# Kernel tuning notes

Hardware: AMD Instinct MI355X
Metric: run time of the kernel (lower is better)

The kernel has to match this reference:

```python
"""Hybrid diffusion / flow-matching backbone: DEPTH layers over a context prefix plus latent tokens.

Inputs: x (BATCH, SEQ, D_MODEL) noisy latent tokens on a GRID_W-wide grid; c (BATCH, D_MODEL)
conditioning vector; ctx (BATCH, CTX_LEN, D_MODEL) context tokens; c_ctx (D_MODEL,) learned
context modulation vector; per-layer weights stacked on a leading DEPTH axis.
Output: (BATCH, SEQ, D_MODEL) final RMS-normalised latent stream.

Per layer (same weights for context and latent tokens):
  h += 1/2 * gate1 * SwiGLU_1(adaLN(RMSNorm(h)))
  h += gate2 * W_out( sum_b sigmoid(g_b) * W_branch_b(mixer_b) )   over three parallel mixers
  h += 1/2 * gate3 * SwiGLU_2(adaLN(RMSNorm(h)))
"""
import jax
import jax.numpy as jnp
from jax import lax

D_MODEL = 2048
BATCH = 4
SEQ = 4096
DEPTH = 2

GRID_W = 64
CTX_LEN = 256
D_FF = 5632
N_MOD = 9
EPS = 1e-6
ROPE_BASE = 10000.0
BLOCK = 128

CONV_WIDTH = 1024
CONV_K = 3

MLA_HEADS = 8
MLA_Q_LORA = 512
MLA_KV_LORA = 256
MLA_NOPE = 128
MLA_ROPE = 64
MLA_V = 128
MLA_SCALE = (MLA_NOPE + MLA_ROPE) ** -0.5

GQA_HEADS = 8
GQA_KV_HEADS = 2
GQA_GROUP = GQA_HEADS // GQA_KV_HEADS
GQA_HEAD_DIM = 128
GQA_SCALE = GQA_HEAD_DIM ** -0.5
WINDOW = 128

N_BRANCH = 3
COLS_CONV = 3 * CONV_WIDTH
COLS_MLA = MLA_Q_LORA + MLA_KV_LORA + MLA_ROPE
COLS_GQA = (GQA_HEADS + 2 * GQA_KV_HEADS) * GQA_HEAD_DIM
COLS_GATE = N_BRANCH * D_MODEL
IN_COLS = COLS_CONV + COLS_MLA + COLS_GQA + COLS_GATE
IN_SPLITS = [COLS_CONV, COLS_CONV + COLS_MLA, COLS_CONV + COLS_MLA + COLS_GQA]


def rmsnorm(x, g):
    xf = x.astype(jnp.float32)
    y = xf * lax.rsqrt(jnp.mean(xf * xf, axis=-1, keepdims=True) + EPS)
    return (y * g.astype(jnp.float32)).astype(x.dtype)


def modulate(x, shift, scale):
    return x * (1 + scale) + shift


def swiglu(x, w_gu, w_down):
    g, u = jnp.split(x @ w_gu, 2, axis=-1)
    return (jax.nn.silu(g) * u) @ w_down


def rope_1d(x, pos, dim):
    inv = ROPE_BASE ** (-jnp.arange(0, dim, 2, dtype=jnp.float32) / dim)
    ang = pos.astype(jnp.float32)[:, None] * inv[None, :]
    cos = jnp.cos(ang)[:, None, :].astype(x.dtype)
    sin = jnp.sin(ang)[:, None, :].astype(x.dtype)
    x1, x2 = jnp.split(x, 2, axis=-1)
    return jnp.concatenate([x1 * cos - x2 * sin, x1 * sin + x2 * cos], axis=-1)


def rope_2d(x, row, col):
    half = x.shape[-1] // 2
    return jnp.concatenate([rope_1d(x[..., :half], row, half),
                            rope_1d(x[..., half:], col, half)], axis=-1)


def short_conv(u, w):
    s = u.shape[1]
    half = CONV_K // 2
    up = jnp.pad(u, ((0, 0), (half, half), (0, 0)))
    return sum(up[:, k:k + s] * w[k] for k in range(CONV_K))


def gated_short_conv(p, w_conv):
    gb, gc, v = jnp.split(p, 3, axis=-1)
    return gb * short_conv(gc * v, w_conv)


def mla_project(p, q_norm, w_qb, kv_norm, w_kvb):
    b, s = p.shape[:2]
    cq, ckv, k_rope = jnp.split(p, [MLA_Q_LORA, MLA_Q_LORA + MLA_KV_LORA], axis=-1)
    q = (rmsnorm(cq, q_norm) @ w_qb).reshape(b, s, MLA_HEADS, MLA_NOPE + MLA_ROPE)
    kv = (rmsnorm(ckv, kv_norm) @ w_kvb).reshape(b, s, MLA_HEADS, MLA_NOPE + MLA_V)
    return q[..., :MLA_NOPE], q[..., MLA_NOPE:], kv[..., :MLA_NOPE], k_rope, kv[..., MLA_NOPE:]


def mla_core(qn, qr, kn, kr, v):
    s = (jnp.einsum("bqhd,bkhd->bhqk", qn, kn)
         + jnp.einsum("bqhd,bkd->bhqk", qr, kr)).astype(jnp.float32) * MLA_SCALE
    pr = jax.nn.softmax(s, axis=-1).astype(v.dtype)
    return jnp.einsum("bhqk,bkhd->bqhd", pr, v)


def mla_latent(qn, qr, kn, kr, v):
    b, s = qn.shape[:2]
    nblk = s // BLOCK

    def to_blocks(t):
        return jnp.moveaxis(t.reshape(b, nblk, BLOCK, *t.shape[2:]), 1, 0)

    out = lax.map(lambda qb: mla_core(qb[0], qb[1], kn, kr, v), (to_blocks(qn), to_blocks(qr)))
    return jnp.moveaxis(out, 0, 1).reshape(b, s, MLA_HEADS * MLA_V)


def gqa_project(p):
    b, s = p.shape[:2]
    q, k, v = jnp.split(p, [GQA_HEADS * GQA_HEAD_DIM, (GQA_HEADS + GQA_KV_HEADS) * GQA_HEAD_DIM], axis=-1)
    return (q.reshape(b, s, GQA_HEADS, GQA_HEAD_DIM),
            k.reshape(b, s, GQA_KV_HEADS, GQA_HEAD_DIM),
            v.reshape(b, s, GQA_KV_HEADS, GQA_HEAD_DIM))


def sink_logits(sink, shape):
    return jnp.broadcast_to(sink.astype(jnp.float32).reshape(GQA_KV_HEADS, GQA_GROUP, 1, 1), shape)


def window_attend(q, k, v, ck, cv, sink):
    b, s = q.shape[:2]
    nblk = s // BLOCK
    qb = q.reshape(b, nblk, BLOCK, GQA_KV_HEADS, GQA_GROUP, GQA_HEAD_DIM)

    def band(t):
        tp = jnp.pad(t, ((0, 0), (BLOCK, BLOCK), (0, 0), (0, 0)))
        tp = tp.reshape(b, nblk + 2, BLOCK, GQA_KV_HEADS, GQA_HEAD_DIM)
        return jnp.concatenate([tp[:, :-2], tp[:, 1:-1], tp[:, 2:]], axis=2)

    kb, vb = band(k), band(v)
    blk = jnp.arange(nblk)[:, None, None]
    qi = blk * BLOCK + jnp.arange(BLOCK)[None, :, None]
    kj = (blk - 1) * BLOCK + jnp.arange(3 * BLOCK)[None, None, :]
    valid = (jnp.abs(kj - qi) <= WINDOW) & (kj >= 0) & (kj < s)
    s_loc = jnp.einsum("bnqkgd,bnpkd->bnkgqp", qb, kb).astype(jnp.float32) * GQA_SCALE
    s_loc = jnp.where(valid[None, :, None, None], s_loc, -jnp.inf)
    s_ctx = jnp.einsum("bnqkgd,bpkd->bnkgqp", qb, ck).astype(jnp.float32) * GQA_SCALE
    s_snk = sink_logits(sink, s_loc.shape[:-1] + (1,))
    pr = jax.nn.softmax(jnp.concatenate([s_loc, s_ctx, s_snk], axis=-1), axis=-1).astype(v.dtype)
    n_loc = 3 * BLOCK
    o = (jnp.einsum("bnkgqp,bnpkd->bnqkgd", pr[..., :n_loc], vb)
         + jnp.einsum("bnkgqp,bpkd->bnqkgd", pr[..., n_loc:n_loc + ck.shape[1]], cv))
    return o.reshape(b, s, GQA_HEADS * GQA_HEAD_DIM)


def ctx_window_attend(cq, ck, cv, sink):
    b, n = cq.shape[:2]
    qg = cq.reshape(b, n, GQA_KV_HEADS, GQA_GROUP, GQA_HEAD_DIM)
    sc = jnp.einsum("bqkgd,bpkd->bkgqp", qg, ck).astype(jnp.float32) * GQA_SCALE
    s_snk = sink_logits(sink, sc.shape[:-1] + (1,))
    pr = jax.nn.softmax(jnp.concatenate([sc, s_snk], axis=-1), axis=-1)[..., :n].astype(cv.dtype)
    o = jnp.einsum("bkgqp,bpkd->bqkgd", pr, cv)
    return o.reshape(b, n, GQA_HEADS * GQA_HEAD_DIM)


def merge_branches(y_conv, y_mla, y_gqa, p_gate, w_bc, w_bm, w_bg, w_out):
    g_c, g_m, g_g = jnp.split(p_gate, N_BRANCH, axis=-1)
    merged = (jax.nn.sigmoid(g_c) * (y_conv @ w_bc)
              + jax.nn.sigmoid(g_m) * (y_mla @ w_bm)
              + jax.nn.sigmoid(g_g) * (y_gqa @ w_bg))
    return merged @ w_out


def token_mixing(px, pc, row, col, conv_w, mla_q_norm, mla_w_qb, mla_kv_norm, mla_w_kvb,
                 gqa_sink, w_bc, w_bm, w_bg, w_out, with_ctx):
    x_conv, x_mla, x_gqa, x_gate = jnp.split(px, IN_SPLITS, axis=-1)
    c_conv, c_mla, c_gqa, c_gate = jnp.split(pc, IN_SPLITS, axis=-1)

    ya_x = gated_short_conv(x_conv, conv_w)

    qn, qr, kn, kr, v = mla_project(x_mla, mla_q_norm, mla_w_qb, mla_kv_norm, mla_w_kvb)
    qr = rope_2d(qr, row, col)
    kr = rope_2d(kr[:, :, None, :], row, col)[:, :, 0, :]
    cqn, cqr, ckn, ckr, cv = mla_project(c_mla, mla_q_norm, mla_w_qb, mla_kv_norm, mla_w_kvb)
    yb_x = mla_latent(qn, qr,
                      jnp.concatenate([kn, ckn], axis=1),
                      jnp.concatenate([kr, ckr], axis=1),
                      jnp.concatenate([v, cv], axis=1))

    q, k, vg = gqa_project(x_gqa)
    q, k = rope_2d(q, row, col), rope_2d(k, row, col)
    cq, ck, cvg = gqa_project(c_gqa)
    yc_x = window_attend(q, k, vg, ck, cvg, gqa_sink)

    out_x = merge_branches(ya_x, yb_x, yc_x, x_gate, w_bc, w_bm, w_bg, w_out)
    if not with_ctx:
        return out_x, None

    b, n = pc.shape[:2]
    ya_c = gated_short_conv(c_conv, conv_w)
    yb_c = mla_core(cqn, cqr, ckn, ckr, cv).reshape(b, n, MLA_HEADS * MLA_V)
    yc_c = ctx_window_attend(cq, ck, cvg, gqa_sink)
    out_c = merge_branches(ya_c, yb_c, yc_c, c_gate, w_bc, w_bm, w_bg, w_out)
    return out_x, out_c


def setup_inputs(seed: int = 0) -> dict:
    key = jax.random.key(seed)
    ks = jax.random.split(key, 25)

    def nrm(i, shape, scale):
        return jax.random.normal(ks[i], shape, jnp.float32) * scale

    def gain(i, shape):
        return 1.0 + nrm(i, shape, 0.01)

    L, D = DEPTH, D_MODEL
    return {
        "x": nrm(0, (BATCH, SEQ, D), 1.0),
        "c": nrm(1, (BATCH, D), 1.0),
        "ctx": nrm(2, (BATCH, CTX_LEN, D), 1.0),
        "c_ctx": nrm(3, (D,), 1.0),
        "ada_w": nrm(4, (L, D, N_MOD * D), 0.5 * D ** -0.5),
        "ada_b": nrm(5, (L, N_MOD * D), 0.01),
        "ffn1_norm": gain(6, (L, D)),
        "ffn1_w_gu": nrm(7, (L, D, 2 * D_FF), D ** -0.5),
        "ffn1_w_down": nrm(8, (L, D_FF, D), D_FF ** -0.5),
        "mix_norm": gain(9, (L, D)),
        "w_in": nrm(10, (L, D, IN_COLS), D ** -0.5),
        "conv_w": nrm(11, (L, CONV_K, CONV_WIDTH), CONV_K ** -0.5),
        "mla_q_norm": gain(12, (L, MLA_Q_LORA)),
        "mla_w_qb": nrm(13, (L, MLA_Q_LORA, MLA_HEADS * (MLA_NOPE + MLA_ROPE)), MLA_Q_LORA ** -0.5),
        "mla_kv_norm": gain(14, (L, MLA_KV_LORA)),
        "mla_w_kvb": nrm(15, (L, MLA_KV_LORA, MLA_HEADS * (MLA_NOPE + MLA_V)), MLA_KV_LORA ** -0.5),
        "gqa_sink": nrm(16, (L, GQA_HEADS), 0.5),
        "w_branch_conv": nrm(17, (L, CONV_WIDTH, D), CONV_WIDTH ** -0.5),
        "w_branch_mla": nrm(18, (L, MLA_HEADS * MLA_V, D), (MLA_HEADS * MLA_V) ** -0.5),
        "w_branch_gqa": nrm(19, (L, GQA_HEADS * GQA_HEAD_DIM, D), (GQA_HEADS * GQA_HEAD_DIM) ** -0.5),
        "w_out": nrm(20, (L, D, D), D ** -0.5),
        "ffn2_norm": gain(21, (L, D)),
        "ffn2_w_gu": nrm(22, (L, D, 2 * D_FF), D ** -0.5),
        "ffn2_w_down": nrm(23, (L, D_FF, D), D_FF ** -0.5),
        "final_norm": gain(24, (D,)),
    }


def reference(x, c, ctx, c_ctx, ada_w, ada_b, ffn1_norm, ffn1_w_gu, ffn1_w_down, mix_norm, w_in,
              conv_w, mla_q_norm, mla_w_qb, mla_kv_norm, mla_w_kvb, gqa_sink, w_branch_conv,
              w_branch_mla, w_branch_gqa, w_out, ffn2_norm, ffn2_w_gu, ffn2_w_down, final_norm):
    seq = x.shape[1]
    n_rows = seq // GRID_W
    row = jnp.repeat(jnp.arange(n_rows, dtype=jnp.int32), GRID_W)
    col = jnp.tile(jnp.arange(GRID_W, dtype=jnp.int32), n_rows)

    silu_c = jax.nn.silu(c)
    silu_cc = jax.nn.silu(c_ctx)[None, :]
    hx, hc = x, ctx
    for l in range(DEPTH):
        with_ctx = l < DEPTH - 1
        mx = [m[:, None, :] for m in jnp.split(silu_c @ ada_w[l] + ada_b[l], N_MOD, axis=-1)]
        mc = [m[:, None, :] for m in jnp.split(silu_cc @ ada_w[l] + ada_b[l], N_MOD, axis=-1)]

        hx = hx + 0.5 * mx[2] * swiglu(modulate(rmsnorm(hx, ffn1_norm[l]), mx[0], mx[1]),
                                       ffn1_w_gu[l], ffn1_w_down[l])
        hc = hc + 0.5 * mc[2] * swiglu(modulate(rmsnorm(hc, ffn1_norm[l]), mc[0], mc[1]),
                                       ffn1_w_gu[l], ffn1_w_down[l])

        px = modulate(rmsnorm(hx, mix_norm[l]), mx[3], mx[4]) @ w_in[l]
        pc = modulate(rmsnorm(hc, mix_norm[l]), mc[3], mc[4]) @ w_in[l]
        yx, yc = token_mixing(px, pc, row, col, conv_w[l], mla_q_norm[l], mla_w_qb[l],
                              mla_kv_norm[l], mla_w_kvb[l], gqa_sink[l], w_branch_conv[l],
                              w_branch_mla[l], w_branch_gqa[l], w_out[l], with_ctx)
        hx = hx + mx[5] * yx

        hx = hx + 0.5 * mx[8] * swiglu(modulate(rmsnorm(hx, ffn2_norm[l]), mx[6], mx[7]),
                                       ffn2_w_gu[l], ffn2_w_down[l])
        if with_ctx:
            hc = hc + mc[5] * yc
            hc = hc + 0.5 * mc[8] * swiglu(modulate(rmsnorm(hc, ffn2_norm[l]), mc[6], mc[7]),
                                           ffn2_w_gu[l], ffn2_w_down[l])
    return rmsnorm(hx, final_norm)
```

## Files before the change

### kernel.hip

```cpp
#include <hip/hip_runtime.h>
#include <cstdio>
#include <cstdint>

#ifndef MK_ONE_LAUNCH
#define MK_ONE_LAUNCH 1
#endif

#define LAS __attribute__((address_space(3)))
#define GAS __attribute__((address_space(1)))
typedef unsigned short bf16_t;
typedef short bf16x8 __attribute__((ext_vector_type(8)));
typedef short s16x4 __attribute__((ext_vector_type(4)));
typedef float f32x4 __attribute__((ext_vector_type(4)));
typedef float f32x2 __attribute__((ext_vector_type(2)));
typedef float f32x16 __attribute__((ext_vector_type(16)));
typedef unsigned u32x4 __attribute__((ext_vector_type(4)));
typedef unsigned u32x2 __attribute__((ext_vector_type(2)));

constexpr int DM = 2048, NBATCH = 4, SEQ = 4096, TL = NBATCH * SEQ, CTXL = 256, TC = NBATCH * CTXL, TT = TL + TC;
constexpr int FF = 5632, NMOD = 9, MODW = NMOD * DM;
constexpr int INC = 11584, INP = 11776;
constexpr int OFF_MLA = 3072, OFF_GQA = 3904, OFF_GATE = 5440;
constexpr float EPS = 1e-6f;
constexpr float LOG2E = 1.4426950408889634f;

constexpr size_t MiB = 1u << 20;
constexpr size_t WS_CTL = 0, CTL_ZERO_BYTES = 1 * MiB;
constexpr size_t WS_MOD = 1 * MiB;
constexpr size_t WS_ROPE = WS_MOD + 768 * 1024;
constexpr size_t WS_SSQ = 2 * MiB;
constexpr size_t WS_W = 4 * MiB;
constexpr size_t W_GU1 = WS_W, W_D1 = W_GU1 + 44 * MiB, W_IN = W_D1 + 22 * MiB, W_QB = W_IN + 46 * MiB, W_KVB = W_QB + 2 * MiB,
                 W_BR = W_KVB + 2 * MiB, W_OUT = W_BR + 12 * MiB, W_GU2 = W_OUT + 8 * MiB, W_D2 = W_GU2 + 44 * MiB, W_END = W_D2 + 22 * MiB;
constexpr size_t WS_H = 208 * MiB;
constexpr size_t WS_XN = WS_H + 136 * MiB;
constexpr size_t WS_BIG = WS_XN + 68 * MiB;
constexpr size_t WS_PCONV = WS_BIG, WS_PMLA = WS_PCONV + 102 * MiB, WS_PGQA = WS_PMLA + 34 * MiB, WS_PGATE = WS_PGQA + 51 * MiB;
constexpr size_t WS_QMLA = WS_PGATE + 204 * MiB + 1 * MiB;
constexpr size_t WS_KMLA = WS_QMLA + 52 * MiB;
constexpr size_t WS_VMLA = WS_KMLA + 52 * MiB;
constexpr size_t WS_W2 = WS_VMLA + 36 * MiB;
constexpr size_t W2_SHIFT = WS_W2 - WS_W;
constexpr size_t WS_PART = WS_W2 + 204 * MiB;
constexpr size_t WS_END = WS_PART + 32 * MiB;
static_assert(W_END <= WS_H, "weights overlap h");
static_assert(WS_END <= 1200ull * MiB, "workspace too large");

constexpr int CW_TMO = 0, CW_BAR = 4096, CW_FILL = 8192;

constexpr int RING_BYTES = 131072, LDSCTL_OFF = 143360, MISC_OFF = LDSCTL_OFF + 320, LDS_BYTES = 147456;
constexpr int NWAVES = 8;

#define LDS_WAIT() asm volatile("s_waitcnt lgkmcnt(0)" ::: "memory")
#define VM_WAIT() asm volatile("s_waitcnt vmcnt(0)" ::: "memory")
__device__ __forceinline__ unsigned f2bf(float f) { unsigned u = __builtin_bit_cast(unsigned, f); return (u + 0x7fffu + ((u >> 16) & 1u)) >> 16; }
__device__ __forceinline__ unsigned pk2(float lo, float hi) { return f2bf(lo) | (f2bf(hi) << 16); }
__device__ __forceinline__ unsigned cvt_pk_bf16(float lo, float hi) { unsigned r; asm volatile("v_cvt_pk_bf16_f32 %0, %1, %2" : "=v"(r) : "v"(lo), "v"(hi)); return r; }
__device__ __forceinline__ float bf2f(unsigned short b) { return __builtin_bit_cast(float, (unsigned)b << 16); }
__device__ __forceinline__ float bflo(unsigned w) { return __builtin_bit_cast(float, w << 16); }
__device__ __forceinline__ float bfhi(unsigned w) { return __builtin_bit_cast(float, w & 0xffff0000u); }
__device__ __forceinline__ float shflx(float v, int o, int lane) { return __builtin_bit_cast(float, __builtin_amdgcn_ds_bpermute((lane ^ o) << 2, __builtin_bit_cast(int, v))); }
__device__ __forceinline__ float wave_sum(float v, int lane) {
#pragma unroll
    for (int o = 1; o < 64; o <<= 1) v += shflx(v, o, lane);
    return v;
}
__device__ __forceinline__ float silu_f(float x) { return x * __builtin_amdgcn_rcpf(1.0f + __builtin_amdgcn_exp2f(-x * LOG2E)); }
__device__ __forceinline__ float sigmoid_f(float x) { return __builtin_amdgcn_rcpf(1.0f + __builtin_amdgcn_exp2f(-x * LOG2E)); }

namespace pg8 {
constexpr int BM = 256, BK = 64, HALF = 128, HTB = HALF * BK * 2, STAGE_BYTES = 8 * HTB, NXCD = 8, WGM = 4;
__host__ __device__ __forceinline__ int lds_byte(int r, int c) { const int st = (r >> 4) * 2 + (c >> 5), rr = r & 15, cc = c & 31, ob = rr * 64 + cc * 2; return st * 1024 + (ob ^ (((ob >> 9) & 1) << 5)); }
__host__ __device__ __forceinline__ void stage_rc(int b, int& R, int& C) { const int st = b / 1024, sb = b % 1024, swz = sb ^ (((sb >> 9) & 1) << 5); R = (st >> 1) * 16 + swz / 64; C = (st & 1) * 32 + (swz % 64) / 2; }
__host__ __device__ __forceinline__ int perm32(int rho) { const int n = rho >> 4, i = rho & 15; return 8 * (i >> 2) + 4 * n + (i & 3); }

struct Unit { int pm, pn, z, k0, nt; };
struct Gemm { const bf16_t* A; const bf16_t* Bt; int lda, ldb, K; size_t zA, zB; };

struct StaticOrder {
    int nM, nN, nwg, G, c, ntk;
    __device__ void init(int nM_, int nN_, int G_, int c_, int K_) { nM = nM_; nN = nN_; nwg = nM * nN; G = G_; c = c_; ntk = K_ / BK; }
    __device__ bool tile(int i, Unit& u) const {
        const long L = (long)i * G + c; if (L >= nwg) return false;
        int wgid = (int)L; { const int q = nwg / NXCD, r = nwg % NXCD, xcd = wgid % NXCD, off = wgid / NXCD; wgid = (xcd < r ? xcd * (q + 1) : r * (q + 1) + (xcd - r) * q) + off; }
        const int nig = WGM * nN, gid = wgid / nig, fm = gid * WGM, gsz = (nM - fm) < WGM ? (nM - fm) : WGM;
        u.pm = fm + ((wgid % nig) % gsz); u.pn = (wgid % nig) / gsz; u.z = 0; u.k0 = 0; u.nt = ntk; return true;
    }
    __device__ bool next(int i, Unit& u) const { return tile(i, u); }
};
struct SplitOrder : StaticOrder {
    int ks;
    __device__ bool next(int i, Unit& u) const {
        const long L = (long)i * G + c;
        if (L < nwg) return tile(i, u);
        const int j = (int)(L - nwg); const int per = nN * (ks > 0 ? ks : 1), r = j % per, kz = r % (ks > 0 ? ks : 1), nts = ntk / (ks > 0 ? ks : 1);
        Unit t; t.pm = 64 + j / per; t.pn = r / (ks > 0 ? ks : 1); t.z = kz; t.nt = nts; t.k0 = kz * nts * BK; u = t;
        return ks > 0 && j < 4 * per;
    }
};
struct WinOrder : StaticOrder {
    bool trim;
    __device__ bool next(int i, Unit& u) const {
        if (!trim) return tile(i, u);
        const long L = (long)i * G + c;
        if (L < nwg) return tile(i, u);
        const int j = (int)(L - nwg); const int t = j % 6;
        Unit w; w.pm = 64 + j / 6; w.pn = t < 4 ? 12 + t : 16 + t; w.z = 0; w.k0 = 0; w.nt = ntk; u = w; return j < 24;
    }
};
struct MergeOrder : StaticOrder {
    __device__ bool next(int i, Unit& u) const { if (!tile(i / 3, u)) return false; u.z = i % 3; return true; }
};

template <class Epi, class Sched, bool ALIGN_EPI>
__device__ __forceinline__ void gemm_phase(LAS unsigned char* lds, const Gemm g, const Sched& S, const Epi& E) {
    int tid = threadIdx.x; asm volatile("" : "+v"(tid));
    const int wid = __builtin_amdgcn_readfirstlane(tid >> 6), lane = tid & 63, wr = wid >> 2, wc = wid & 3, fr = lane & 15, fq = lane >> 4;
    unsigned voffA[2], voffB[2];
#pragma unroll
    for (int i = 0; i < 2; ++i) { int R, C; stage_rc(tid * 16 + i * 8192, R, C); const int Rb = Epi::PERM ? ((R & ~31) + perm32(R & 31)) : R;
        voffA[i] = (unsigned)(R * g.lda + C) * 2u; voffB[i] = (unsigned)(Rb * g.ldb + C) * 2u; }
    const size_t kstep = (size_t)(BK * 2);
    const size_t hstepA = (size_t)HALF * g.lda * 2, hstepB = (size_t)HALF * g.ldb * 2;
    const size_t tstepA = 2 * hstepA, tstepB = 2 * hstepB;
    const unsigned ldsw = (unsigned)wid * 1024u;
    const int aoff = lds_byte(wr * 64 + fr, fq * 8), boff = lds_byte(wc * 32 + fr, fq * 8);
#define PG8_UA(u) ((const char*)g.A + (size_t)(u).pm * tstepA + (size_t)(u).z * g.zA + (size_t)(u).k0 * 2)
#define PG8_UB(u) ((const char*)g.Bt + (size_t)(u).pn * tstepB + (size_t)(u).z * g.zB + (size_t)(u).k0 * 2)
#define PG8_SA(b, h) (((b) * 2 + (h)) * HTB)
#define PG8_SB(b, h) ((4 + (b) * 2 + (h)) * HTB)
#define PG8_STAGE(bufoff, gbase, voff) do { _Pragma("unroll") for (int _i = 0; _i < 2; ++_i) \
        __builtin_amdgcn_global_load_lds((const unsigned*)((const char*)(gbase) + (voff)[_i]), (LAS unsigned*)(lds + (bufoff) + ldsw + _i * 8192), 16, 0, 0); } while (0)
#define PG8_LDA(dst, b, h) do { _Pragma("unroll") for (int m = 0; m < 4; ++m) _Pragma("unroll") for (int k = 0; k < 2; ++k) dst[m][k] = *(const LAS bf16x8*)(lds + PG8_SA(b, h) + aoff + m * 2048 + k * 1024); } while (0)
#define PG8_LDB(dst, b, h) do { _Pragma("unroll") for (int n = 0; n < 2; ++n) _Pragma("unroll") for (int k = 0; k < 2; ++k) dst[n][k] = *(const LAS bf16x8*)(lds + PG8_SB(b, h) + boff + n * 2048 + k * 1024); } while (0)
#define PG8_MMA(ai, bj, At, Bt) do { __builtin_amdgcn_s_setprio(1); _Pragma("unroll") for (int m = 0; m < 4; ++m) _Pragma("unroll") for (int n = 0; n < 2; ++n) _Pragma("unroll") for (int k = 0; k < 2; ++k) \
        acc[ai][bj][m][n] = __builtin_amdgcn_mfma_f32_16x16x32_bf16(Bt[n][k], At[m][k], acc[ai][bj][m][n], 0, 0, 0); __builtin_amdgcn_s_setprio(0); } while (0)
#define PG8_WAIT_V(n) asm volatile("s_waitcnt vmcnt(" #n ")" ::: "memory")
#define PG8_WAIT_L(n) asm volatile("s_waitcnt lgkmcnt(" #n ")" ::: "memory")
#define PG8_BAR __builtin_amdgcn_s_barrier()
#define PG8_SCHED __builtin_amdgcn_sched_barrier(0)
    Unit cur, nxt; int ui = 0;
    if (!S.next(0, cur)) return;
    f32x4 acc[2][2][4][2];
#pragma unroll
    for (int a = 0; a < 2; ++a)
#pragma unroll
        for (int b = 0; b < 2; ++b)
#pragma unroll
            for (int m = 0; m < 4; ++m)
#pragma unroll
                for (int n = 0; n < 2; ++n) acc[a][b][m][n] = (f32x4){0.f, 0.f, 0.f, 0.f};
    bf16x8 At[4][2], B0[2][2], B1[2][2];
    const char* cA = PG8_UA(cur); const char* cB = PG8_UB(cur);
    PG8_STAGE(PG8_SB(0, 0), cB, voffB); PG8_STAGE(PG8_SB(0, 1), cB + hstepB, voffB); PG8_STAGE(PG8_SA(0, 0), cA, voffA); PG8_STAGE(PG8_SA(0, 1), cA + hstepA, voffA);
    if (wr == 1) PG8_BAR;
    PG8_WAIT_V(2); PG8_BAR;
    PG8_STAGE(PG8_SB(1, 0), cB + kstep, voffB); PG8_STAGE(PG8_SA(1, 0), cA + kstep, voffA); PG8_STAGE(PG8_SB(1, 1), cB + hstepB + kstep, voffB);
    PG8_WAIT_V(6); PG8_BAR;
    for (;;) {
        const bool has_next = S.next(ui + 1, nxt);
        const char* nA = has_next ? PG8_UA(nxt) : cA; const char* nB = has_next ? PG8_UB(nxt) : cB;
        int nt = __builtin_amdgcn_readfirstlane(cur.nt); asm volatile("" : "+s"(nt));
#pragma nounroll
        for (int t = 0; t < nt; t += 2) {
            const bool last = (t == nt - 2);
            const char* a1 = cA + (size_t)(t + 1) * kstep;
            const char* a2 = last ? nA : cA + (size_t)(t + 2) * kstep; const char* b2 = last ? nB : cB + (size_t)(t + 2) * kstep;
            const char* a3 = a2 + kstep; const char* b3 = b2 + kstep;
            PG8_LDB(B0, 0, 0); PG8_LDB(B1, 0, 1); PG8_SCHED; PG8_LDA(At, 0, 0); PG8_STAGE(PG8_SA(1, 1), a1 + hstepA, voffA);
            PG8_WAIT_V(8); PG8_WAIT_L(0); PG8_BAR; PG8_MMA(0, 0, At, B0); PG8_MMA(0, 1, At, B1); PG8_BAR; PG8_SCHED;
            PG8_LDA(At, 0, 1); PG8_STAGE(PG8_SB(0, 0), b2, voffB); PG8_STAGE(PG8_SB(0, 1), b2 + hstepB, voffB); PG8_STAGE(PG8_SA(0, 0), a2, voffA);
            PG8_WAIT_V(8); PG8_WAIT_L(0); PG8_BAR; PG8_MMA(1, 0, At, B0); PG8_MMA(1, 1, At, B1); PG8_BAR; PG8_SCHED;
            PG8_LDB(B0, 1, 0); PG8_LDB(B1, 1, 1); PG8_SCHED; PG8_LDA(At, 1, 0); PG8_STAGE(PG8_SA(0, 1), a2 + hstepA, voffA);
            PG8_WAIT_V(8); PG8_WAIT_L(0); PG8_BAR; PG8_MMA(0, 0, At, B0); PG8_MMA(0, 1, At, B1); PG8_BAR; PG8_SCHED;
            PG8_LDA(At, 1, 1); PG8_STAGE(PG8_SB(1, 0), b3, voffB); PG8_STAGE(PG8_SB(1, 1), b3 + hstepB, voffB); PG8_STAGE(PG8_SA(1, 0), a3, voffA);
            PG8_WAIT_V(8); PG8_WAIT_L(0); PG8_BAR; PG8_MMA(1, 0, At, B0); PG8_MMA(1, 1, At, B1); PG8_BAR; PG8_SCHED;
        }
        if constexpr (ALIGN_EPI) { if (wr == 0) PG8_BAR; }
        { int fr_ = fr, fq_ = fq; asm volatile("" : "+v"(fr_), "+v"(fq_));
          E(acc, cur, wr, wc, fr_, fq_); }
        if (!has_next) break;
        if (!(Epi::KEEP && cur.z < 2)) {
#pragma unroll
        for (int a = 0; a < 2; ++a)
#pragma unroll
            for (int b = 0; b < 2; ++b)
#pragma unroll
                for (int m = 0; m < 4; ++m)
#pragma unroll
                    for (int n = 0; n < 2; ++n) acc[a][b][m][n] = (f32x4){0.f, 0.f, 0.f, 0.f};
        }
        cur = nxt; cA = nA; cB = nB; ++ui;
        if constexpr (ALIGN_EPI) { if (wr == 1) PG8_BAR; }
    }
    PG8_WAIT_V(0);
    if constexpr (!ALIGN_EPI) { if (wr == 0) PG8_BAR; }
    PG8_BAR;
#undef PG8_UA
#undef PG8_UB
#undef PG8_SA
#undef PG8_SB
#undef PG8_STAGE
#undef PG8_LDA
#undef PG8_LDB
#undef PG8_MMA
#undef PG8_WAIT_V
#undef PG8_WAIT_L
#undef PG8_BAR
#undef PG8_SCHED
}

typedef f32x4 (&AccRef)[2][2][4][2];

__device__ __forceinline__ void store8(bf16_t* p, f32x4 v0, f32x4 v1) {
    u32x4 w; w.x = cvt_pk_bf16(v0[0], v0[1]); w.y = cvt_pk_bf16(v0[2], v0[3]); w.z = cvt_pk_bf16(v1[0], v1[1]); w.w = cvt_pk_bf16(v1[2], v1[3]);
    *(u32x4*)p = w;
}
__device__ __forceinline__ void store4(bf16_t* p, f32x4 v) { u32x2 w; w.x = cvt_pk_bf16(v[0], v[1]); w.y = cvt_pk_bf16(v[2], v[3]); *(u32x2*)p = w; }

struct EpiSwiGLU {
    static constexpr bool PERM = true, KEEP = false;
    bf16_t* O;
    __device__ __forceinline__ void operator()(AccRef acc, const Unit& u, int wr, int wc, int fr, int fq) const {
        const int row0 = u.pm * BM + wr * 64 + fr, col0 = u.pn * 128 + wc * 32 + 8 * fq;
#pragma unroll
        for (int ai = 0; ai < 2; ++ai)
#pragma unroll
            for (int m = 0; m < 4; ++m) {
                f32x4 h0, h1;
#pragma unroll
                for (int e = 0; e < 4; ++e) { h0[e] = silu_f(acc[ai][0][m][0][e]) * acc[ai][1][m][0][e]; h1[e] = silu_f(acc[ai][0][m][1][e]) * acc[ai][1][m][1][e]; }
                store8(O + (size_t)(row0 + ai * HALF + m * 16) * FF + col0, h0, h1);
            }
    }
};

struct EpiResid {
    static constexpr bool PERM = false, KEEP = false;
    const float* base_lat; const float* base_ctx; float* out; const float* modl; int midx; float coef;
    float* part;
    __device__ __forceinline__ void operator()(AccRef acc, const Unit& u, int wr, int wc, int fr, int fq) const {
        const bool split = part != nullptr && u.pm >= 64;
        const int mrow = u.pm < 64 ? (u.pm >> 4) : 4;
        const float* mp = modl + (size_t)mrow * MODW + midx * DM;
        const unsigned long long slab = (unsigned long long)part + ((size_t)u.z * TC + (size_t)(u.pm - 64) * BM) * DM * 4;
        const unsigned long long ba = split ? slab : (unsigned long long)base_lat + (size_t)u.pm * BM * DM * 4;
        const unsigned long long oa = split ? slab : (unsigned long long)out + (size_t)u.pm * BM * DM * 4;
        const float* bp = (const float*)(const GAS float*)ba; float* op = (float*)(GAS float*)oa;
        const int odd = fr & 1;
        const int colo = u.pn * BM + wc * 32 + 4 * fq;
        const int col0 = colo + 16 * odd;
        f32x4 gv[2][2];
#pragma unroll
        for (int bj = 0; bj < 2; ++bj)
#pragma unroll
            for (int n = 0; n < 2; ++n) { gv[bj][n] = *(const f32x4*)(mp + colo + bj * HALF + n * 16) * coef; if (split) gv[bj][n] = (f32x4){1.f, 1.f, 1.f, 1.f}; }
#pragma unroll
        for (int ai = 0; ai < 2; ++ai) {
            f32x4 b[4][2][2];
#pragma unroll
            for (int m = 0; m < 4; ++m) { const size_t off = (size_t)(ai * HALF + wr * 64 + m * 16 + (fr & ~1)) * DM + col0;
#pragma unroll
                for (int bj = 0; bj < 2; ++bj)
#pragma unroll
                    for (int pr = 0; pr < 2; ++pr) { b[m][bj][pr] = (f32x4){0.f, 0.f, 0.f, 0.f}; if (!split) b[m][bj][pr] = *(const f32x4*)(bp + off + (size_t)pr * DM + bj * HALF); } }
            asm volatile("" ::: "memory");
#pragma unroll
            for (int m = 0; m < 4; ++m) { const size_t off = (size_t)(ai * HALF + wr * 64 + m * 16 + (fr & ~1)) * DM + col0;
#pragma unroll
                for (int bj = 0; bj < 2; ++bj) {
                    const f32x4 a0 = gv[bj][0] * acc[ai][bj][m][0], a1 = gv[bj][1] * acc[ai][bj][m][1];
                    f32x4 t;
#pragma unroll
                    for (int e = 0; e < 4; ++e) { const float sv = odd ? a0[e] : a1[e];
                        t[e] = __builtin_bit_cast(float, __builtin_amdgcn_mov_dpp(__builtin_bit_cast(int, sv), 0xB1, 0xF, 0xF, true)); }
                    f32x4 p0, p1;
#pragma unroll
                    for (int e = 0; e < 4; ++e) { p0[e] = odd ? t[e] : a0[e]; p1[e] = odd ? a1[e] : t[e]; }
                    *(f32x4*)(op + off + bj * HALF) = b[m][bj][0] + p0;
                    *(f32x4*)(op + off + (size_t)DM + bj * HALF) = b[m][bj][1] + p1; } }
            asm volatile("" ::: "memory");
        }
    }
};

struct EpiWin {
    static constexpr bool PERM = true, KEEP = false;
    bf16_t *pconv, *pmla, *pgqa, *pgate; float* ssq; const float* cos64; const float* sin64;
    __device__ __forceinline__ void plain(AccRef acc, bf16_t* O, int ldc, int colt, const Unit& u, int wr, int wc, int fr, int fq) const {
        const int row0 = u.pm * BM + wr * 64 + fr, col0 = colt + wc * 32 + 8 * fq;
#pragma unroll
        for (int ai = 0; ai < 2; ++ai)
#pragma unroll
            for (int m = 0; m < 4; ++m) { bf16_t* rowp = O + (size_t)(row0 + ai * HALF + m * 16) * ldc + col0;
#pragma unroll
                for (int bj = 0; bj < 2; ++bj) store8(rowp + bj * HALF, acc[ai][bj][m][0], acc[ai][bj][m][1]); }
    }
    __device__ __forceinline__ void operator()(AccRef acc, const Unit& u, int wr, int wc, int fr, int fq) const {
        const int pn = u.pn;
        if (pn < 12) { plain(acc, pconv, 3072, pn * 256, u, wr, wc, fr, fq); }
        else if (pn < 16) {
            plain(acc, pmla, 1024, (pn - 12) * 256, u, wr, wc, fr, fq);
            if (pn < 15) {
#pragma unroll
                for (int ai = 0; ai < 2; ++ai)
#pragma unroll
                    for (int m = 0; m < 4; ++m) { float s = 0.f;
#pragma unroll
                        for (int bj = 0; bj < 2; ++bj)
#pragma unroll
                            for (int n = 0; n < 2; ++n) { const f32x4 x = acc[ai][bj][m][n]; s += (x[0] * x[0] + x[1] * x[1]) + (x[2] * x[2] + x[3] * x[3]); }
                        s += shflx(s, 16, fr + 16 * fq); s += shflx(s, 32, fr + 16 * fq);
                        if (fq == 0) ssq[(size_t)(u.pm * BM + ai * HALF + wr * 64 + m * 16 + fr) * 16 + (pn - 12) * 4 + wc] = s; }
            }
        }
        else if (pn < 21) {
            const bool lat = u.pm < 64; const bool rowtype = wc < 2;
            const int i0 = 16 * (wc & 1) + 4 * fq, d1base = rowtype ? (16 * wc + 4 * fq) : (16 * wc + 4 * fq + 32);
            const int rpos = (4 * u.pm + 2 * 0 + wr) & 63;
#pragma unroll
            for (int ai = 0; ai < 2; ++ai)
#pragma unroll
                for (int m = 0; m < 4; ++m) {
                    f32x4 cs = (f32x4){1.f, 1.f, 1.f, 1.f}, sn = (f32x4){0.f, 0.f, 0.f, 0.f};
                    if (lat) { const int pos = rowtype ? ((rpos + 2 * ai) & 63) : (16 * m + fr); cs = *(const f32x4*)(cos64 + pos * 32 + i0); sn = *(const f32x4*)(sin64 + pos * 32 + i0); }
                    bf16_t* rowp = pgqa + (size_t)(u.pm * BM + ai * HALF + wr * 64 + m * 16 + fr) * 1536 + (2 * (pn - 16)) * 128 + d1base;
#pragma unroll
                    for (int bj = 0; bj < 2; ++bj) { const f32x4 x1 = acc[ai][bj][m][0], x2 = acc[ai][bj][m][1];
                        store4(rowp + bj * 128, x1 * cs - x2 * sn); store4(rowp + bj * 128 + 32, x1 * sn + x2 * cs); }
                }
        }
        else if (pn == 21) { plain(acc, pgqa, 1536, 1280, u, wr, wc, fr, fq); }
        else {
            const int row0 = u.pm * BM + wr * 64 + fr, col0 = (pn - 22) * 256 + wc * 32 + 8 * fq;
#pragma unroll
            for (int ai = 0; ai < 2; ++ai)
#pragma unroll
                for (int m = 0; m < 4; ++m) { bf16_t* rowp = pgate + (size_t)(row0 + ai * HALF + m * 16) * 6144 + col0;
#pragma unroll
                    for (int bj = 0; bj < 2; ++bj) { f32x4 a, b;
#pragma unroll
                        for (int e = 0; e < 4; ++e) { a[e] = sigmoid_f(acc[ai][bj][m][0][e]); b[e] = sigmoid_f(acc[ai][bj][m][1][e]); }
                        store8(rowp + bj * HALF, a, b); } }
        }
    }
};

struct EpiMlaQ {
    static constexpr bool PERM = true, KEEP = false;
    bf16_t* Q; const float* ssq; const float* cos32; const float* sin32;
    __device__ __forceinline__ void operator()(AccRef acc, const Unit& u, int wr, int wc, int fr, int fq) const {
        const int pn = u.pn; const bool lat = u.pm < 64;
        const int rpos = (4 * u.pm + wr) & 63;
        float rq[2][4];
#pragma unroll
        for (int ai = 0; ai < 2; ++ai)
#pragma unroll
            for (int m = 0; m < 4; ++m) { const int row = u.pm * BM + ai * HALF + wr * 64 + m * 16 + fr;
                const f32x4 s0 = *(const f32x4*)(ssq + (size_t)row * 16), s1 = *(const f32x4*)(ssq + (size_t)row * 16 + 4);
                rq[ai][m] = __builtin_amdgcn_rsqf(((s0[0] + s0[1]) + (s0[2] + s0[3]) + (s1[0] + s1[1]) + (s1[2] + s1[3])) * (1.0f / 512.0f) + EPS); }
        if (pn < 4) {
#pragma unroll
            for (int ai = 0; ai < 2; ++ai)
#pragma unroll
                for (int m = 0; m < 4; ++m) { const int row = u.pm * BM + ai * HALF + wr * 64 + m * 16 + fr;
#pragma unroll
                    for (int bj = 0; bj < 2; ++bj) store8(Q + (size_t)row * 1536 + (2 * pn + bj) * 192 + wc * 32 + 8 * fq, acc[ai][bj][m][0] * rq[ai][m], acc[ai][bj][m][1] * rq[ai][m]); }
        } else {
            const bool rowtype = (wc & 1) == 0; const int d1base = rowtype ? 4 * fq : 32 + 4 * fq;
#pragma unroll
            for (int ai = 0; ai < 2; ++ai) {
                f32x4 cs[4], sn[4];
#pragma unroll
                for (int m = 0; m < 4; ++m) { cs[m] = (f32x4){1.f, 1.f, 1.f, 1.f}; sn[m] = (f32x4){0.f, 0.f, 0.f, 0.f};
                    if (lat) { const int pos = rowtype ? ((rpos + 2 * ai) & 63) : (16 * m + fr); cs[m] = *(const f32x4*)(cos32 + pos * 16 + 4 * fq); sn[m] = *(const f32x4*)(sin32 + pos * 16 + 4 * fq); } }
#pragma unroll
                for (int m = 0; m < 4; ++m) { const int row = u.pm * BM + ai * HALF + wr * 64 + m * 16 + fr;
#pragma unroll
                    for (int bj = 0; bj < 2; ++bj) { const int head = 2 * (2 * (pn - 4) + bj) + (wc >> 1);
                        const f32x4 x1 = acc[ai][bj][m][0] * rq[ai][m], x2 = acc[ai][bj][m][1] * rq[ai][m];
                        bf16_t* p = Q + (size_t)row * 1536 + head * 192 + 128 + d1base;
                        store4(p, x1 * cs[m] - x2 * sn[m]); store4(p + 16, x1 * sn[m] + x2 * cs[m]); } }
            }
        }
    }
};
struct EpiMlaKV {
    static constexpr bool PERM = true, KEEP = false;
    bf16_t* KM; bf16_t* VM; const float* ssq;
    __device__ __forceinline__ void operator()(AccRef acc, const Unit& u, int wr, int wc, int fr, int fq) const {
        const int h = u.pn;
        float rk[2][4];
#pragma unroll
        for (int ai = 0; ai < 2; ++ai)
#pragma unroll
            for (int m = 0; m < 4; ++m) { const int row = u.pm * BM + ai * HALF + wr * 64 + m * 16 + fr;
                const f32x4 s0 = *(const f32x4*)(ssq + (size_t)row * 16 + 8);
                rk[ai][m] = __builtin_amdgcn_rsqf(((s0[0] + s0[1]) + (s0[2] + s0[3])) * (1.0f / 256.0f) + EPS); }
#pragma unroll
        for (int ai = 0; ai < 2; ++ai)
#pragma unroll
            for (int m = 0; m < 4; ++m) { const int row = u.pm * BM + ai * HALF + wr * 64 + m * 16 + fr;
                store8(KM + (size_t)row * 1536 + h * 192 + wc * 32 + 8 * fq, acc[ai][0][m][0] * rk[ai][m], acc[ai][0][m][1] * rk[ai][m]);
                store8(VM + (size_t)row * 1024 + h * 128 + wc * 32 + 8 * fq, acc[ai][1][m][0] * rk[ai][m], acc[ai][1][m][1] * rk[ai][m]); }
    }
};
struct EpiMerge {
    static constexpr bool PERM = true, KEEP = true;
    const bf16_t* gate; bf16_t* O;
    __device__ __forceinline__ static f32x4 gclamp(unsigned lo, unsigned hi) { f32x4 g = (f32x4){bflo(lo), bfhi(lo), bflo(hi), bfhi(hi)};
#pragma unroll
        for (int e = 0; e < 4; ++e) g[e] = fmaxf(g[e], 1e-4f);
        return g; }
    __device__ __forceinline__ void operator()(AccRef acc, const Unit& u, int wr, int wc, int fr, int fq) const {
        const int col0 = u.pn * BM + wc * 32 + 8 * fq;
#pragma unroll
        for (int ai = 0; ai < 2; ++ai)
#pragma unroll
            for (int mh = 0; mh < 2; ++mh) {
                u32x4 ga[2][2], gb[2][2];
#pragma unroll
                for (int mm = 0; mm < 2; ++mm) { const int m = mh * 2 + mm; const size_t row = (size_t)(u.pm * BM + ai * HALF + wr * 64 + m * 16 + fr);
#pragma unroll
                    for (int bj = 0; bj < 2; ++bj) { const bf16_t* gp = gate + row * 6144 + u.z * 2048 + col0 + bj * HALF; ga[mm][bj] = *(const u32x4*)gp; gb[mm][bj] = ga[mm][bj]; if (u.z < 2) gb[mm][bj] = *(const u32x4*)(gp + 2048); } }
                asm volatile("" ::: "memory");
#pragma unroll
                for (int mm = 0; mm < 2; ++mm) { const int m = mh * 2 + mm; const size_t row = (size_t)(u.pm * BM + ai * HALF + wr * 64 + m * 16 + fr);
#pragma unroll
                    for (int bj = 0; bj < 2; ++bj) {
                        const f32x4 a0 = gclamp(ga[mm][bj].x, ga[mm][bj].y), a1 = gclamp(ga[mm][bj].z, ga[mm][bj].w);
                        if (u.z < 2) {
                            const f32x4 b0 = gclamp(gb[mm][bj].x, gb[mm][bj].y), b1 = gclamp(gb[mm][bj].z, gb[mm][bj].w);
#pragma unroll
                            for (int e = 0; e < 4; ++e) { acc[ai][bj][m][0][e] *= a0[e] * __builtin_amdgcn_rcpf(b0[e]); acc[ai][bj][m][1][e] *= a1[e] * __builtin_amdgcn_rcpf(b1[e]); }
                        } else store8(O + row * DM + col0 + bj * HALF, acc[ai][bj][m][0] * a0, acc[ai][bj][m][1] * a1);
                    } }
                asm volatile("" ::: "memory");
            }
    }
};
}

namespace att {
constexpr int NW = 8, QBLK = 32, KVBLK = 64;
constexpr int SHM_V = KVBLK * 128 * 2;
#define SBAR() __builtin_amdgcn_sched_barrier(0)
__device__ __forceinline__ int crow(int r, int hi) { return (r & 3) + 8 * (r >> 2) + 4 * hi; }
__device__ __forceinline__ bf16x8 ld8(const bf16_t* p) { return *reinterpret_cast<const bf16x8*>(p); }

template <int DQK> struct SM {
    static constexpr float SCALE = DQK == 192 ? 0.07216878364870322f : 0.08838834764831845f;
    static constexpr float C = SCALE * LOG2E;
    static constexpr float THRS = 8.f / SCALE;
    __device__ static __forceinline__ void partialSM(f32x16& p0, f32x16& p1, float& m_reg, float& mn, float& alpha) {
        float pmax = p0[0];
#pragma unroll
        for (int r = 1; r < 16; ++r) pmax = fmaxf(pmax, p0[r]);
#pragma unroll
        for (int r = 0; r < 16; ++r) pmax = fmaxf(pmax, p1[r]);
        { auto rr = __builtin_amdgcn_permlane32_swap(__float_as_uint(pmax), __float_as_uint(pmax), false, false);
          pmax = fmaxf(__uint_as_float(rr[0]), __uint_as_float(rr[1])); }
        if (__builtin_expect(__all(pmax - m_reg <= THRS), 1)) { mn = m_reg; alpha = 1.f; }
        else { mn = fmaxf(m_reg, pmax); alpha = __builtin_amdgcn_exp2f((m_reg - mn) * C); m_reg = mn; }
        const float mnC = -mn * C;
#pragma unroll
        for (int r = 0; r < 16; ++r) p0[r] = fmaf(p0[r], C, mnC);
#pragma unroll
        for (int r = 0; r < 16; ++r) p1[r] = fmaf(p1[r], C, mnC);
#pragma unroll
        for (int r = 0; r < 16; ++r) p0[r] = __builtin_amdgcn_exp2f(p0[r]);
    }
};
__device__ __forceinline__ void finishSM(f32x16& p0, f32x16& p1, float alpha, float& l_reg, bf16x8& pa0, bf16x8& pa1, bf16x8& pa2, bf16x8& pa3) {
#pragma unroll
    for (int r = 0; r < 16; ++r) p1[r] = __builtin_amdgcn_exp2f(p1[r]);
    float ps = 0;
#pragma unroll
    for (int r = 0; r < 16; ++r) ps += p0[r];
#pragma unroll
    for (int r = 0; r < 16; ++r) ps += p1[r];
    { auto rr = __builtin_amdgcn_permlane32_swap(__float_as_uint(ps), __float_as_uint(ps), false, false);
      ps = __uint_as_float(rr[0]) + __uint_as_float(rr[1]); }
    l_reg = l_reg * alpha + ps;
#define PK4(P, BASE, OUT) do { unsigned a0 = cvt_pk_bf16(P[BASE + 0], P[BASE + 1]), a1 = cvt_pk_bf16(P[BASE + 2], P[BASE + 3]);   \
    unsigned b0 = cvt_pk_bf16(P[BASE + 4], P[BASE + 5]), b1 = cvt_pk_bf16(P[BASE + 6], P[BASE + 7]);                              \
    auto r0 = __builtin_amdgcn_permlane32_swap(a0, b0, false, false); auto r1 = __builtin_amdgcn_permlane32_swap(a1, b1, false, false); \
    u32x4 w = {r0[0], r1[0], r0[1], r1[1]}; OUT = *reinterpret_cast<bf16x8*>(&w); } while (0)
    PK4(p0, 0, pa0); PK4(p0, 8, pa1); PK4(p1, 0, pa2); PK4(p1, 8, pa3);
#undef PK4
}
template <int DQK, int NREG> __device__ __forceinline__ void qkt(f32x16& p0, f32x16& p1, const char* Ks, const bf16x8* qr, const char* qst, int r32, int hi) {
    constexpr int RS = DQK * 2;
    p0 = f32x16{}; p1 = f32x16{};
#pragma unroll
    for (int d0 = 0; d0 < DQK / 16; ++d0) { const int cb = (d0 * 16 + hi * 8) * 2;
        const bf16x8 b0 = *reinterpret_cast<const bf16x8*>(Ks + r32 * RS + (cb ^ ((r32 & 7) << 4)));
        const bf16x8 b1 = *reinterpret_cast<const bf16x8*>(Ks + (32 + r32) * RS + (cb ^ ((r32 & 7) << 4)));
        const bf16x8 q = d0 < NREG ? qr[d0 < NREG ? d0 : 0] : *reinterpret_cast<const bf16x8*>(qst + (d0 - NREG) * 1024);
        p0 = __builtin_amdgcn_mfma_f32_32x32x16_bf16(b0, q, p0, 0, 0, 0);
        p1 = __builtin_amdgcn_mfma_f32_32x32x16_bf16(b1, q, p1, 0, 0, 0); }
}
__device__ __forceinline__ int v_st(int k, int c) { const int kk = (k & ~0xC) | ((k & 4) << 1) | ((k & 8) >> 1); return ((kk >> 3) * 4 + (c >> 5)) * 512 + ((kk & 7) * 32 + (c & 31)) * 2; }
__device__ __forceinline__ int v_rd_base(int lane) { return ((lane & 3) << 3) | (((lane >> 2) & 3) << 6) | (((lane >> 4) & 1) << 5) | (((lane >> 5) & 1) << 8); }
constexpr int v_rd_off(int d0, int ks, int half) { return d0 * 512 + ks * 4096 + half * 2048; }
template <int OFF> __device__ __forceinline__ s16x4 tr_read(int vb) {
    s16x4 r; asm volatile("ds_read_b64_tr_b16 %0, %1 offset:%2" : "=&v"(r) : "v"(vb), "i"(OFF) : "memory"); return r;
}
template <int D0> __device__ __forceinline__ void pv_one(f32x16& od, int vb, bf16x8 pa0, bf16x8 pa1, bf16x8 pa2, bf16x8 pa3) {
    const s16x4 l0 = tr_read<v_rd_off(D0, 0, 0)>(vb), h0 = tr_read<v_rd_off(D0, 0, 1)>(vb), l1 = tr_read<v_rd_off(D0, 1, 0)>(vb), h1 = tr_read<v_rd_off(D0, 1, 1)>(vb);
    const s16x4 l2 = tr_read<v_rd_off(D0, 2, 0)>(vb), h2 = tr_read<v_rd_off(D0, 2, 1)>(vb), l3 = tr_read<v_rd_off(D0, 3, 0)>(vb), h3 = tr_read<v_rd_off(D0, 3, 1)>(vb);
    asm volatile("s_waitcnt lgkmcnt(0)" ::: "memory"); SBAR();
#define PK(L, H) (bf16x8){L[0], L[1], L[2], L[3], H[0], H[1], H[2], H[3]}
    od = __builtin_amdgcn_mfma_f32_32x32x16_bf16(pa0, PK(l0, h0), od, 0, 0, 0);
    od = __builtin_amdgcn_mfma_f32_32x32x16_bf16(pa1, PK(l1, h1), od, 0, 0, 0);
    od = __builtin_amdgcn_mfma_f32_32x32x16_bf16(pa2, PK(l2, h2), od, 0, 0, 0);
    od = __builtin_amdgcn_mfma_f32_32x32x16_bf16(pa3, PK(l3, h3), od, 0, 0, 0);
#undef PK
}
__device__ __forceinline__ void pv_d0(f32x16* o, int vb, bf16x8 pa0, bf16x8 pa1, bf16x8 pa2, bf16x8 pa3) {
    pv_one<0>(o[0], vb, pa0, pa1, pa2, pa3); pv_one<1>(o[1], vb, pa0, pa1, pa2, pa3); pv_one<2>(o[2], vb, pa0, pa1, pa2, pa3); pv_one<3>(o[3], vb, pa0, pa1, pa2, pa3);
}

#ifndef ATT_NREGQ
#define ATT_NREGQ 12
#endif
template <int DQK, int LDQ, int LDK, int LDV, int LDO, bool WINDOW, bool SINK>
__device__ __forceinline__ void attn_unit(const bf16_t* __restrict__ Qb, const bf16_t* __restrict__ Kb, const bf16_t* __restrict__ Vb, bf16_t* __restrict__ Ob,
                                          int rowA0, int nA, int rowB0, int NT, int qpos0, int kposB0, float sinkl2, char* lds) {
    constexpr int RS = DQK * 2, SHM_K = KVBLK * DQK * 2, NKC = DQK / 64, ND0 = DQK / 16, NREG = ND0 > 8 ? ATT_NREGQ : ND0, GPR = DQK / 8;
    using S = SM<DQK>;
    int tid = threadIdx.x; asm volatile("" : "+v"(tid));
    const int wid = __builtin_amdgcn_readfirstlane(tid >> 6), lane = tid & 63, r32 = lane & 31, hi = lane >> 5;
    char* V_lds = lds; char* K_lds = lds + 2 * SHM_V;
    float* ws = (float*)(lds + 2 * SHM_V + 3 * SHM_K) + wid * 64; float* li_l = ws; float* al_l = ws + 32;
    float m_reg = -1e30f, l_reg = 0; f32x16 o[4] = {}; bf16x8 qr[NREG];
    const bf16_t* Qw = Qb + (long)(wid * QBLK + r32) * LDQ + hi * 8;
    char* qst = lds + 2 * SHM_V + 3 * SHM_K + NW * 64 * 4 + wid * ((ND0 - NREG) * 1024) + lane * 16;
#pragma unroll
    for (int d0 = 0; d0 < NREG; ++d0) qr[d0] = ld8(Qw + d0 * 16);
#pragma unroll
    for (int d0 = NREG; d0 < ND0; ++d0) *reinterpret_cast<bf16x8*>(qst + (d0 - NREG) * 1024) = ld8(Qw + d0 * 16);
    unsigned voffK[NKC], voffV[2];
#pragma unroll
    for (int i = 0; i < NKC; ++i) { const int G = (i * 8 + wid) * 64 + lane, r = G / GPR, gp = G - r * GPR, g = gp ^ (r & 7); voffK[i] = (unsigned)(r * LDK + g * 8) * 2u; }
#pragma unroll
    for (int i = 0; i < 2; ++i) { const int G = (i * 8 + wid) * 64 + lane, st = G >> 5, kk = (st >> 2) * 8 + ((G >> 2) & 7), c = (st & 3) * 32 + (G & 3) * 8;
        const int k = (kk & ~0xC) | ((kk & 4) << 1) | ((kk & 8) >> 1); voffV[i] = (unsigned)(k * LDV + c) * 2u; }
    const unsigned ldsw = (unsigned)wid * 1024u;
    LAS unsigned char* Kl = (LAS unsigned char*)K_lds; LAS unsigned char* Vl = (LAS unsigned char*)V_lds;
    const int vb0 = (int)(uintptr_t)V_lds + v_rd_base(lane);
#define KROW(t) ((t) < nA ? rowA0 + (t) * KVBLK : rowB0 + ((t) - nA) * KVBLK)
#define KDMA(t, slot) do { const char* kb_ = (const char*)(Kb + (long)KROW(t) * LDK); _Pragma("unroll") for (int i_ = 0; i_ < NKC; ++i_) \
        __builtin_amdgcn_global_load_lds((const unsigned*)(kb_ + voffK[i_]), (LAS unsigned*)(Kl + (slot) * SHM_K + ldsw + i_ * 8192), 16, 0, 0); } while (0)
#define VDMA(t, slot) do { const char* vb_ = (const char*)(Vb + (long)KROW(t) * LDV); _Pragma("unroll") for (int i_ = 0; i_ < 2; ++i_) \
        __builtin_amdgcn_global_load_lds((const unsigned*)(vb_ + voffV[i_]), (LAS unsigned*)(Vl + (slot) * SHM_V + ldsw + i_ * 8192), 16, 0, 0); } while (0)
#define RESC(a) do { if (__any((a) < 1.f)) { if (hi == 0) al_l[r32] = (a); asm volatile("s_waitcnt lgkmcnt(0)" ::: "memory"); \
    _Pragma("unroll") for (int d = 0; d < 4; ++d) _Pragma("unroll") for (int r = 0; r < 16; ++r) o[d][r] *= al_l[crow(r, hi)]; } } while (0)
#define MASK(P0, P1, t) do { if (WINDOW && (t) >= nA) { const int kj0_ = kposB0 + ((t) - nA) * KVBLK - (qpos0 + wid * QBLK + r32); \
    _Pragma("unroll") for (int r = 0; r < 16; ++r) { const int dk_ = kj0_ + crow(r, hi); if (dk_ > 128 || dk_ < -128) P0[r] = -INFINITY; if (dk_ + 32 > 128 || dk_ + 32 < -128) P1[r] = -INFINITY; } } } while (0)
#define LBAR() do { asm volatile("s_waitcnt lgkmcnt(0)" ::: "memory"); __builtin_amdgcn_s_barrier(); asm volatile("" ::: "memory"); } while (0)
#define STEP_END(more) do { if (more) { if (NKC == 3) asm volatile("s_waitcnt vmcnt(3)" ::: "memory"); else asm volatile("s_waitcnt vmcnt(2)" ::: "memory"); } else asm volatile("s_waitcnt vmcnt(0)" ::: "memory"); \
    LBAR(); { const int t_ = kcur; kcur = knext; knext = kfree; kfree = t_; } vsl ^= 1; } while (0)
#define STEP(j, C0, C1, mnC, alC, P0, P1, alP) do { const bool more_ = (j) + 2 < NT; VDMA(j, vsl); if (more_) KDMA((j) + 2, kfree); SBAR(); \
    qkt<DQK, NREG>(C0, C1, K_lds + kcur * SHM_K, qr, qst, r32, hi); MASK(C0, C1, j); \
    finishSM(P0, P1, alP, l_reg, pa0, pa1, pa2, pa3); SBAR(); \
    pv_d0(o, vb0 + (vsl ^ 1) * SHM_V, pa0, pa1, pa2, pa3); S::partialSM(C0, C1, m_reg, mnC, alC); \
    RESC(alC); STEP_END(more_); } while (0)
    f32x16 pA0, pA1, pB0, pB1; float mnA, mnB, alA, alB; bf16x8 pa0, pa1, pa2, pa3;
    int kcur = 0, knext = 1, kfree = 2, vsl = 0;
    KDMA(0, 0); KDMA(1, 1);
    asm volatile("s_waitcnt vmcnt(0)" ::: "memory"); LBAR();
    { const bool more_ = 2 < NT; VDMA(0, vsl); if (more_) KDMA(2, kfree); SBAR();
      qkt<DQK, NREG>(pA0, pA1, K_lds + kcur * SHM_K, qr, qst, r32, hi); MASK(pA0, pA1, 0); S::partialSM(pA0, pA1, m_reg, mnA, alA);
      STEP_END(more_); }
    for (int j = 1; j + 1 < NT; j += 2) {
        STEP(j, pB0, pB1, mnB, alB, pA0, pA1, alA);
        STEP(j + 1, pA0, pA1, mnA, alA, pB0, pB1, alB);
    }
    STEP(NT - 1, pB0, pB1, mnB, alB, pA0, pA1, alA);
    finishSM(pB0, pB1, alB, l_reg, pa0, pa1, pa2, pa3); SBAR();
    pv_d0(o, vb0 + (vsl ^ 1) * SHM_V, pa0, pa1, pa2, pa3);
    if (SINK) l_reg += __builtin_amdgcn_exp2f(sinkl2 - m_reg * S::C);
    if (hi == 0) li_l[r32] = l_reg; asm volatile("s_waitcnt lgkmcnt(0)" ::: "memory");
    float rli[16];
#pragma unroll
    for (int r = 0; r < 16; ++r) rli[r] = __builtin_amdgcn_rcpf(li_l[crow(r, hi)]);
    bf16_t* Ow = Ob + (long)(wid * QBLK) * LDO;
#pragma unroll
    for (int r = 0; r < 16; ++r) { const int orow = crow(r, hi);
#pragma unroll
        for (int d0 = 0; d0 < 4; ++d0) Ow[(long)orow * LDO + d0 * 32 + r32] = (bf16_t)f2bf(o[d0][r] * rli[r]); }
    __syncthreads();
#undef KROW
#undef KDMA
#undef VDMA
#undef RESC
#undef MASK
#undef STEP
#undef STEP_END
#undef LBAR
}
#undef SBAR
}

#define XB_TMO      128
#define XB_XCNT(j)  (256  + 64 * (j))
#define XB_XSUB(j)  (1280 + 64 * (j))
#define XB_XGEN(j)  (2304 + 64 * (j))
#define XB_TOP      3328
#define XB_TOPGEN   3392
#define XCD_BAR_WORDS 3456
#define XB_SPIN_CAP (1u << 18)
__device__ __forceinline__ unsigned xb_ld(unsigned* p)              { return __hip_atomic_load(p, __ATOMIC_RELAXED, __HIP_MEMORY_SCOPE_AGENT); }
__device__ __forceinline__ unsigned xb_add(unsigned* p, unsigned v) { return __hip_atomic_fetch_add(p, v, __ATOMIC_RELAXED, __HIP_MEMORY_SCOPE_AGENT); }
__device__ __forceinline__ unsigned xb_xcc_id() { return (unsigned)__builtin_amdgcn_s_getreg((3 << 11) | 20) & 0xFu; }
#define XB_SPIN(cond, bar) do { unsigned _sp = 0; while (cond) { __builtin_amdgcn_s_sleep(1); \
    if ((++_sp & 255u) == 0u) { if (xb_ld(&(bar)[XB_TMO])) break; if (_sp > XB_SPIN_CAP) { atomicAdd(&(bar)[XB_TMO], 1u); break; } } } } while (0)
struct XcdBarrier { unsigned* bar; unsigned x; volatile LAS unsigned* st; };
__device__ __forceinline__ XcdBarrier xcd_barrier_post(unsigned* bar, volatile LAS unsigned* st) {
    XcdBarrier b; b.bar = bar; b.x = xb_xcc_id(); b.st = st;
    if (threadIdx.x == 0) (void)xb_add(&bar[XB_XCNT(b.x)], 1u);
    return b;
}
__device__ __forceinline__ void xcd_barrier_complete(unsigned* bar, unsigned x, unsigned& nloc, unsigned& nx) {
    const unsigned G = gridDim.x * gridDim.y * gridDim.z;
    unsigned sum, cnt, mine, sp = 0u;
    for (;;) {
        sum = 0u; cnt = 0u; mine = 0u;
#pragma unroll
        for (unsigned j = 0; j < 16; ++j) { const unsigned c = xb_ld(&bar[XB_XCNT(j)]); sum += c; cnt += (c > 0u) ? 1u : 0u; mine = (j == x) ? c : mine; }
        if (sum == G) break;
        __builtin_amdgcn_s_sleep(1);
        if ((++sp & 255u) == 0u) { if (xb_ld(&bar[XB_TMO])) break; if (sp > XB_SPIN_CAP) { atomicAdd(&bar[XB_TMO], 1u); break; } }
    }
    nloc = mine > 0u ? mine : 1u; nx = cnt > 0u ? cnt : 1u;
}
__device__ __forceinline__ void xcd_barrier_census(const XcdBarrier& b) {
    if (threadIdx.x == 0) { unsigned nloc, nx; xcd_barrier_complete(b.bar, b.x, nloc, nx); b.st[0] = nloc; b.st[1] = nx; }
    __syncthreads();
}
__device__ __forceinline__ void xcd_barrier(const XcdBarrier& b) {
    asm volatile("s_waitcnt vmcnt(0)" ::: "memory");
    __syncthreads();
    if (threadIdx.x == 0) {
        unsigned* bar = b.bar;
        __builtin_amdgcn_s_waitcnt(0);
        unsigned nloc = b.st[0], nx = b.st[1];
        if (nloc == 0u) { nloc = 1u; nx = 1u; }
        const unsigned old = xb_add(&bar[XB_XSUB(b.x)], 1u);
        const unsigned gen = old / nloc;
        if (old + 1u == (gen + 1u) * nloc) {
            __builtin_amdgcn_fence(__ATOMIC_RELEASE, "agent");
            asm volatile("s_waitcnt vmcnt(0)" ::: "memory");
            const unsigned og = xb_add(&bar[XB_TOP], 1u);
            const unsigned tg = og / nx;
            if (og + 1u == (tg + 1u) * nx) xb_add(&bar[XB_TOPGEN], 1u);
            else XB_SPIN(xb_ld(&bar[XB_TOPGEN]) == tg, bar);
            __builtin_amdgcn_fence(__ATOMIC_ACQUIRE, "agent");
            xb_add(&bar[XB_XGEN(b.x)], 1u);
            asm volatile("s_waitcnt vmcnt(0)" ::: "memory");
        } else {
            XB_SPIN(xb_ld(&bar[XB_XGEN(b.x)]) == gen, bar);
            __builtin_amdgcn_fence(__ATOMIC_ACQUIRE, "agent");
            asm volatile("s_waitcnt vmcnt(0)" ::: "memory");
        }
    }
    __syncthreads();
}

struct Args { const float* in[25]; float* out; unsigned char* ws; int ph_lo, ph_hi; };
enum { I_X = 0, I_C, I_CTX, I_CCTX, I_ADAW, I_ADAB, I_F1N, I_F1GU, I_F1D, I_MIXN, I_WIN, I_CONVW, I_QN, I_WQB, I_KVN, I_WKVB, I_SINK, I_WBC, I_WBM, I_WBG, I_WOUT, I_F2N, I_F2GU, I_F2D, I_FINN };

__device__ __forceinline__ int gqa_dim2phys(int d) { int i, n, p; if (d < 64) { i = d & 31; n = d >> 5; p = i; } else { i = (d - 64) & 31; n = (d - 64) >> 5; p = 32 + i; } const int wc = p >> 4, fq = (p >> 2) & 3, e = p & 3; return 32 * wc + 8 * fq + 4 * n + e; }
__device__ __forceinline__ int mla_dim2phys(int hh, int d) { int i, n, pp; if (d < 32) { i = d & 15; n = d >> 4; pp = i; } else { i = (d - 32) & 15; n = (d - 32) >> 4; pp = 16 + i; } const int p = 32 * hh + pp; const int wc = p >> 4, fq = (p >> 2) & 3, e = p & 3; return 32 * wc + 8 * fq + 4 * n + e; }
__device__ __forceinline__ int phys_row(int mode, int c) {
    if (mode == 0) return c;
    if (mode == 1) { return c < FF ? 256 * (c >> 7) + (c & 127) : 256 * ((c - FF) >> 7) + 128 + ((c - FF) & 127); }
    if (mode == 2) {
        if (c < OFF_GQA) return c;
        if (c < OFF_GATE) { const int j = c - OFF_GQA; if (j >= 1280) return 4096 + j; return 4096 + (j >> 7) * 128 + gqa_dim2phys(j & 127); }
        return 5632 + (c - OFF_GATE);
    }
    { const int h = c / 192, d = c - h * 192; if (d < 128) return h * 128 + d; return 1024 + (h >> 1) * 128 + mla_dim2phys(h & 1, d - 128); }
}
__device__ __forceinline__ void transpose_item(const float* __restrict__ W, int K, int N, bf16_t* __restrict__ WT, int mode, const float* __restrict__ kscale, LAS float* scr, int item, int lane) {
    const int nblk = N / 32, kb = item / nblk, nb = item - kb * nblk, k0 = 64 * kb, n0 = 32 * nb;
    float tv[32];
#pragma unroll
    for (int i = 0; i < 32; ++i) tv[i] = W[(size_t)(k0 + 2 * i + (lane >> 5)) * N + n0 + (lane & 31)];
#pragma unroll
    for (int i = 0; i < 32; ++i) { const int kk = 2 * i + (lane >> 5); float v = tv[i]; if (kscale) v *= kscale[k0 + kk]; scr[kk * 33 + (lane & 31)] = v; }
    LDS_WAIT(); asm volatile("" ::: "memory");
    const int c = lane & 7;
#pragma unroll
    for (int j = 0; j < 4; ++j) { const int n = (lane >> 3) + 8 * j; const LAS float* s = scr + (8 * c) * 33 + n;
        u32x4 o; o.x = pk2(s[0 * 33], s[1 * 33]); o.y = pk2(s[2 * 33], s[3 * 33]); o.z = pk2(s[4 * 33], s[5 * 33]); o.w = pk2(s[6 * 33], s[7 * 33]);
        *(u32x4*)(WT + (size_t)phys_row(mode, n0 + n) * K + k0 + 8 * c) = o; }
    LDS_WAIT(); asm volatile("" ::: "memory");
}


constexpr int PT_OFF = LDSCTL_OFF + 512;
__device__ __forceinline__ unsigned long long inaddr(unsigned pto, int k) {
    const unsigned long long v = *(const LAS unsigned long long*)(uintptr_t)(pto + 8u * (unsigned)k);
    const unsigned lo = __builtin_amdgcn_readfirstlane((unsigned)v), hi = __builtin_amdgcn_readfirstlane((unsigned)(v >> 32));
    return ((unsigned long long)hi << 32) | lo;
}
template <class T> __device__ __forceinline__ T* gptr(unsigned long long a) { return (T*)(GAS T*)a; }
__device__ __forceinline__ const float* inptr(unsigned pto, int k) { return gptr<const float>(inaddr(pto, k)); }
struct Frame {
    LAS unsigned char* lds; int tid, lane, wave, G, vcu;
};
__device__ __forceinline__ Frame fresh(const Frame& F0) { Frame F = F0; int t = threadIdx.x; asm volatile("" : "+v"(t)); F.tid = t; F.lane = t & 63; F.wave = __builtin_amdgcn_readfirstlane(t >> 6); return F; }

constexpr int CV_GU = (DM / 64) * (2 * FF / 32), CV_D = (FF / 64) * (DM / 32), CV_IN = (DM / 64) * (INC / 32), CV_QB = (512 / 64) * (1536 / 32), CV_KVB = (256 / 64) * (2048 / 32),
              CV_BR = (1024 / 64) * (DM / 32), CV_OUT = (DM / 64) * (DM / 32);
constexpr int CV_NITEMS = 2 * CV_GU + 2 * CV_D + CV_IN + CV_QB + CV_KVB + 3 * CV_BR + CV_OUT, CV_NTOT = CV_NITEMS + 192;
__device__ __forceinline__ void convert_item(unsigned pto, unsigned char* wsb, int l, LAS float* scr, int it, int lane) {
    if (it >= CV_NITEMS) {
        unsigned zz = 0u; asm volatile("" : "+v"(zz));
        u32x4* z = (u32x4*)(wsb + W_IN + (size_t)(OFF_MLA + 832 + (it - CV_NITEMS)) * DM * 2);
#pragma unroll
        for (int i = 0; i < 4; ++i) z[lane + 64 * i] = (u32x4){zz, zz, zz, zz};
        return;
    }
    int r = it, idx = I_F1GU, K = DM, N = 2 * FF, mode = 1, ksi = -1; size_t lstr = (size_t)DM * 2 * FF, woff = W_GU1; bool hit = false;
#define CV_CASE(cnt, idx_, lstr_, K_, N_, woff_, mode_, ksi_) if (!hit) { if (r < (cnt)) { hit = true; idx = (idx_); lstr = (lstr_); K = (K_); N = (N_); woff = (woff_); mode = (mode_); ksi = (ksi_); } else r -= (cnt); }
    CV_CASE(CV_GU, I_F1GU, (size_t)DM * 2 * FF, DM, 2 * FF, W_GU1, 1, -1)
    CV_CASE(CV_GU, I_F2GU, (size_t)DM * 2 * FF, DM, 2 * FF, W_GU2, 1, -1)
    CV_CASE(CV_D, I_F1D, (size_t)FF * DM, FF, DM, W_D1, 0, -1)
    CV_CASE(CV_D, I_F2D, (size_t)FF * DM, FF, DM, W_D2, 0, -1)
    CV_CASE(CV_IN, I_WIN, (size_t)DM * INC, DM, INC, W_IN, 2, -1)
    CV_CASE(CV_QB, I_WQB, (size_t)512 * 1536, 512, 1536, W_QB, 3, I_QN)
    CV_CASE(CV_KVB, I_WKVB, (size_t)256 * 2048, 256, 2048, W_KVB, 0, I_KVN)
    CV_CASE(CV_BR, I_WBC, (size_t)1024 * DM, 1024, DM, W_BR, 0, -1)
    CV_CASE(CV_BR, I_WBM, (size_t)1024 * DM, 1024, DM, W_BR + 4 * MiB, 0, -1)
    CV_CASE(CV_BR, I_WBG, (size_t)1024 * DM, 1024, DM, W_BR + 8 * MiB, 0, -1)
    CV_CASE(CV_OUT, I_WOUT, (size_t)DM * DM, DM, DM, W_OUT, 0, -1)
#undef CV_CASE
    const float* ks = ksi >= 0 ? inptr(pto, ksi) + l * K : nullptr;
    transpose_item(inptr(pto, idx) + (size_t)l * lstr, K, N, (bf16_t*)(wsb + woff), mode, ks, scr, r, lane);
}
__device__ __forceinline__ void convert_weights(const Frame& F0, unsigned pto, unsigned char* ws, int l) {
    const Frame F = fresh(F0);
    LAS float* scr = (LAS float*)(F.lds + F.wave * 16384);
    const int gw = F.vcu * NWAVES + F.wave, NGW = F.G * NWAVES;
    for (int it = gw; it < CV_NTOT; it += NGW) convert_item(pto, ws, l, scr, it, F.lane);
}
constexpr int CV_BATCH = 16;
__device__ __forceinline__ bool fill_step(volatile LAS unsigned* st, int wave, int lane, GAS unsigned* ctr, unsigned pto, unsigned char* ws, LAS float* scr) {
    unsigned cur = (unsigned)__builtin_amdgcn_readfirstlane((int)st[8 + 2 * wave]), end = (unsigned)__builtin_amdgcn_readfirstlane((int)st[9 + 2 * wave]);
    if (cur == end) {
        if ((unsigned)__builtin_amdgcn_readfirstlane((int)__hip_atomic_load(ctr, __ATOMIC_RELAXED, __HIP_MEMORY_SCOPE_AGENT)) * (unsigned)CV_BATCH >= (unsigned)CV_NTOT) return false;
        unsigned tk = 0u; if (lane == 0) tk = __hip_atomic_fetch_add(ctr, 1u, __ATOMIC_RELAXED, __HIP_MEMORY_SCOPE_AGENT);
        tk = (unsigned)__builtin_amdgcn_readfirstlane((int)tk);
        cur = tk * CV_BATCH; end = cur + CV_BATCH;
        if (cur >= (unsigned)CV_NTOT) return false;
        if (end > (unsigned)CV_NTOT) end = (unsigned)CV_NTOT;
    }
    convert_item(pto, ws + W2_SHIFT, 1, scr, (int)cur, lane);
    if (lane == 0) { st[8 + 2 * wave] = cur + 1u; st[9 + 2 * wave] = end; }
    return true;
}
__device__ __forceinline__ void convert_finish(const Frame& F0, unsigned pto, unsigned char* ws, GAS unsigned* ctr, volatile LAS unsigned* st) {
    const Frame F = fresh(F0);
    LAS float* scr = (LAS float*)(F.lds + F.wave * 16384);
    while (fill_step(st, F.wave, F.lane, ctr, pto, ws, scr)) {}
}


__device__ __forceinline__ void slack_fill(const Frame& F0, unsigned pto, unsigned char* ws, GAS unsigned* ctr, volatile LAS unsigned* st, int n) {
    const Frame F = fresh(F0);
    LAS float* scr = (LAS float*)(F.lds + F.wave * 16384);
    for (int k = 0; k < n; ++k) if (!fill_step(st, F.wave, F.lane, ctr, pto, ws, scr)) break;
}

__device__ __forceinline__ void mod_gemv(const Frame& F0, unsigned pto, unsigned char* ws) {
    const Frame F = fresh(F0);
    LAS float* sv = (LAS float*)F.lds;
    LAS float* red = (LAS float*)(F.lds + 40960);
    for (int i = F.tid; i < 5 * DM; i += NWAVES * 64) { const int r = i >> 11, k = i & 2047; const float x = r < 4 ? inptr(pto, I_C)[r * DM + k] : inptr(pto, I_CCTX)[k]; sv[i] = silu_f(x); }
    __syncthreads();
    float* MOD = (float*)(ws + WS_MOD);
    const int half = F.lane >> 5, cl = F.lane & 31;
    for (int unit = blockIdx.x; unit < 2 * 144; unit += F.G) {
        const int l = unit / 144, cb = unit - l * 144;
        const float* wp = inptr(pto, I_ADAW) + ((size_t)l * DM + F.wave * 256 + half) * MODW + cb * 128 + cl * 4;
        f32x4 acc[5];
#pragma unroll
        for (int r = 0; r < 5; ++r) acc[r] = (f32x4){0.f, 0.f, 0.f, 0.f};
#pragma unroll 8
        for (int it = 0; it < 128; ++it) { const f32x4 w = *(const f32x4*)(wp + (size_t)it * 2 * MODW); const int k = F.wave * 256 + it * 2 + half;
#pragma unroll
            for (int r = 0; r < 5; ++r) acc[r] += w * sv[r * DM + k]; }
#pragma unroll
        for (int r = 0; r < 5; ++r) *(LAS f32x4*)(red + ((F.wave * 2 + half) * 5 + r) * 128 + cl * 4) = acc[r];
        __syncthreads();
        for (int o = F.tid; o < 640; o += NWAVES * 64) { const int r = o >> 7, cc = o & 127; float s = 0.f;
#pragma unroll
            for (int p = 0; p < 16; ++p) s += red[(p * 5 + r) * 128 + cc];
            MOD[((size_t)l * 5 + r) * MODW + cb * 128 + cc] = s + inptr(pto, I_ADAB)[(size_t)l * MODW + cb * 128 + cc]; }
        __syncthreads();
    }
}
__device__ __forceinline__ void rope_tables(const Frame& F0, unsigned char* ws) {
    const Frame F = fresh(F0);
    if (blockIdx.x != 0) return;
    float* c64 = (float*)(ws + WS_ROPE); float* s64 = c64 + 2048; float* c32 = s64 + 2048; float* s32 = c32 + 1024;
    for (int i = F.tid; i < 2048; i += NWAVES * 64) { const int pos = i >> 5, f = i & 31; const float inv = __builtin_amdgcn_exp2f(-(float)f * (13.287712379549449f / 32.0f)); const float ang = (float)pos * inv;
        c64[i] = cosf(ang); s64[i] = sinf(ang); }
    for (int i = F.tid; i < 1024; i += NWAVES * 64) { const int pos = i >> 4, f = i & 15; const float inv = __builtin_amdgcn_exp2f(-(float)f * (13.287712379549449f / 16.0f)); const float ang = (float)pos * inv;
        c32[i] = cosf(ang); s32[i] = sinf(ang); }
}

__device__ __forceinline__ void norm_phase(const Frame& F0, const float* src_lat, const float* src_ctx, const float* gain, const float* modl, int ishift, int iscale, bf16_t* XN, int nrows,
                                           const float* part, const float* fgate, float fcoef, float* hctx_out) {
    const Frame F = fresh(F0);
    const int gw = F.vcu * NWAVES + F.wave, NGW = F.G * NWAVES;
    for (int row = gw; row < nrows; row += NGW) {
        const float* src = row < TL ? src_lat + (size_t)row * DM : src_ctx + (size_t)(row - TL) * DM;
        const int mrow = row < TL ? (row >> 12) : 4;
        const float* sh = modl + (size_t)mrow * MODW + ishift * DM; const float* sc = modl + (size_t)mrow * MODW + iscale * DM;
        f32x4 v[8]; float ss = 0.f;
        if (part != nullptr && row >= TL) {
            const float* pr = part + (size_t)(row - TL) * DM;
#pragma unroll
            for (int j = 0; j < 8; ++j) { const int c = 256 * j + 4 * F.lane;
                const f32x4 p = (*(const f32x4*)(pr + c) + *(const f32x4*)(pr + (size_t)TC * DM + c)) + (*(const f32x4*)(pr + (size_t)2 * TC * DM + c) + *(const f32x4*)(pr + (size_t)3 * TC * DM + c));
                v[j] = *(const f32x4*)(src + c) + (*(const f32x4*)(fgate + c) * fcoef) * p;
                *(f32x4*)(hctx_out + (size_t)(row - TL) * DM + c) = v[j];
                ss += (v[j][0] * v[j][0] + v[j][1] * v[j][1]) + (v[j][2] * v[j][2] + v[j][3] * v[j][3]); }
        } else {
#pragma unroll
        for (int j = 0; j < 8; ++j) { v[j] = *(const f32x4*)(src + 256 * j + 4 * F.lane); ss += (v[j][0] * v[j][0] + v[j][1] * v[j][1]) + (v[j][2] * v[j][2] + v[j][3] * v[j][3]); }
        }
        const float r = 1.0f / sqrtf(wave_sum(ss, F.lane) * (1.0f / DM) + EPS);
#pragma unroll
        for (int j = 0; j < 8; ++j) { const int c = 256 * j + 4 * F.lane; const f32x4 g = *(const f32x4*)(gain + c), s1 = *(const f32x4*)(sc + c), s0 = *(const f32x4*)(sh + c);
            const f32x4 y = (v[j] * r) * g * (s1 + 1.0f) + s0;
            u32x2 w; w.x = pk2(y[0], y[1]); w.y = pk2(y[2], y[3]); *(u32x2*)(XN + (size_t)row * DM + c) = w; }
    }
}
__device__ __forceinline__ void final_norm(const Frame& F0, const float* H, const float* gain, float* out) {
    const Frame F = fresh(F0);
    const int gw = F.vcu * NWAVES + F.wave, NGW = F.G * NWAVES;
    for (int row = gw; row < TL; row += NGW) {
        const float* src = H + (size_t)row * DM; f32x4 v[8]; float ss = 0.f;
#pragma unroll
        for (int j = 0; j < 8; ++j) { v[j] = *(const f32x4*)(src + 256 * j + 4 * F.lane); ss += (v[j][0] * v[j][0] + v[j][1] * v[j][1]) + (v[j][2] * v[j][2] + v[j][3] * v[j][3]); }
        const float r = 1.0f / sqrtf(wave_sum(ss, F.lane) * (1.0f / DM) + EPS);
#pragma unroll
        for (int j = 0; j < 8; ++j) { const int c = 256 * j + 4 * F.lane; const f32x4 g = *(const f32x4*)(gain + c); *(f32x4*)(out + (size_t)row * DM + c) = (v[j] * r) * g; }
    }
}
__device__ __forceinline__ void conv_phase(const Frame& F0, bf16_t* P, const float* cw, int nrows) {
    const Frame F = fresh(F0);
    const int gw = F.vcu * NWAVES + F.wave, NGW = F.G * NWAVES;
    for (int item = gw; item < nrows * 2; item += NGW) {
        const int row = item >> 1, ch0 = (item & 1) * 512 + F.lane * 8;
        bool first, last; if (row < TL) { const int t = row & (SEQ - 1); first = t == 0; last = t == SEQ - 1; } else { const int t = (row - TL) & (CTXL - 1); first = t == 0; last = t == CTXL - 1; }
        const bf16_t* rp = P + (size_t)row * 3072 + ch0;
        const u32x4 gb = *(const u32x4*)rp, gc0 = *(const u32x4*)(rp + 1024), v0 = *(const u32x4*)(rp + 2048);
        u32x4 gcm = (u32x4){0u, 0u, 0u, 0u}, vm = gcm, gcp = gcm, vp = gcm;
        if (!first) { gcm = *(const u32x4*)(rp - 3072 + 1024); vm = *(const u32x4*)(rp - 3072 + 2048); }
        if (!last) { gcp = *(const u32x4*)(rp + 3072 + 1024); vp = *(const u32x4*)(rp + 3072 + 2048); }
        const f32x4 w0a = *(const f32x4*)(cw + ch0), w0b = *(const f32x4*)(cw + ch0 + 4), w1a = *(const f32x4*)(cw + 1024 + ch0), w1b = *(const f32x4*)(cw + 1024 + ch0 + 4),
                    w2a = *(const f32x4*)(cw + 2048 + ch0), w2b = *(const f32x4*)(cw + 2048 + ch0 + 4);
        u32x4 o;
#pragma unroll
        for (int q = 0; q < 4; ++q) {
            const float wl0 = q < 2 ? w0a[2 * q] : w0b[2 * q - 4], wh0 = q < 2 ? w0a[2 * q + 1] : w0b[2 * q - 3];
            const float wl1 = q < 2 ? w1a[2 * q] : w1b[2 * q - 4], wh1 = q < 2 ? w1a[2 * q + 1] : w1b[2 * q - 3];
            const float wl2 = q < 2 ? w2a[2 * q] : w2b[2 * q - 4], wh2 = q < 2 ? w2a[2 * q + 1] : w2b[2 * q - 3];
            const float lo = bflo(gb[q]) * (wl0 * bflo(gcm[q]) * bflo(vm[q]) + wl1 * bflo(gc0[q]) * bflo(v0[q]) + wl2 * bflo(gcp[q]) * bflo(vp[q]));
            const float hi = bfhi(gb[q]) * (wh0 * bfhi(gcm[q]) * bfhi(vm[q]) + wh1 * bfhi(gc0[q]) * bfhi(v0[q]) + wh2 * bfhi(gcp[q]) * bfhi(vp[q]));
            o[q] = pk2(lo, hi);
        }
        *(u32x4*)(P + (size_t)row * 3072 + ch0) = o;
    }
}
__device__ __forceinline__ void krope_phase(const Frame& F0, const bf16_t* PMLA, bf16_t* KM, const float* cos32, const float* sin32) {
    const Frame F = fresh(F0);
    const int gw = F.vcu * NWAVES + F.wave, NGW = F.G * NWAVES; const int d = F.lane;
    for (int row = gw; row < TT; row += NGW) {
        const float x = bf2f(PMLA[(size_t)row * 1024 + 768 + d]); const float y = shflx(x, 16, d);
        float o = x;
        if (row < TL) { const int t = row & (SEQ - 1); const int pos = d < 32 ? (t >> 6) : (t & 63); const float c = cos32[pos * 16 + (d & 15)], s = sin32[pos * 16 + (d & 15)];
            o = (d & 16) ? (y * s + x * c) : (x * c - y * s); }
        const bf16_t ob = (bf16_t)f2bf(o);
#pragma unroll
        for (int h = 0; h < 8; ++h) KM[(size_t)row * 1536 + h * 192 + 128 + d] = ob;
    }
}

__global__ void __launch_bounds__(NWAVES * 64, 2) hybrid_fwd(Args args) {
    extern __shared__ __attribute__((aligned(16))) unsigned char lds_raw[];
    Frame F; F.lds = (LAS unsigned char*)lds_raw; F.tid = threadIdx.x; F.lane = F.tid & 63; F.wave = __builtin_amdgcn_readfirstlane(F.tid >> 6);
    F.G = gridDim.x; { const int bx = blockIdx.x; F.vcu = (F.G % 8 == 0) ? (bx % 8) * (F.G / 8) + bx / 8 : bx; }
    unsigned char* ws = args.ws;
    unsigned* ctl = (unsigned*)(ws + WS_CTL);
    volatile LAS unsigned* MISC = (volatile LAS unsigned*)(F.lds + MISC_OFF);
    for (int u = F.tid; u < (LDS_BYTES - LDSCTL_OFF) / 4; u += NWAVES * 64) ((LAS unsigned*)(F.lds + LDSCTL_OFF))[u] = 0u;
    __syncthreads();
    if (F.tid < 25) ((LAS unsigned long long*)(F.lds + PT_OFF))[F.tid] = (unsigned long long)args.in[F.tid];
    if (F.tid == 25) ((LAS unsigned long long*)(F.lds + PT_OFF))[25] = (unsigned long long)args.out;
    __syncthreads();
    const int lo = args.ph_lo, hi = args.ph_hi;
    const bool multi = (hi - lo) > 1;
    XcdBarrier bar; bar.bar = ctl + CW_BAR; bar.x = 0; bar.st = nullptr;
    if (multi) bar = xcd_barrier_post(ctl + CW_BAR, MISC + 8);
#ifndef PHT_MASK
#define PHT_MASK 0x7fff
#endif
#define PHT(j) ((PHT_MASK >> (j)) & 1)
#ifndef DUP_MASK
#define DUP_MASK 0
#endif
#define NREP(j) (((DUP_MASK >> (j)) & 1) ? 2 : 1)
#define IN(k) (lo <= (k) && (k) < hi)
#define SEAM(k) do { if (IN(k) && IN((k) + 1)) xcd_barrier(bar); } while (0)
#define PH_BEGIN GAS unsigned char* wsg = (GAS unsigned char*)ws; asm volatile("" : "+s"(wsg)); unsigned pto = PT_OFF; asm volatile("" : "+s"(pto)); const int bx = (int)blockIdx.x; (void)bx; (void)pto; unsigned char* wsp = (unsigned char*)wsg; (void)wsp;
#define WSP(T, off) ((T*)(GAS T*)(wsg + (off)))
#define MODL (WSP(const float, WS_MOD) + (size_t)l * 5 * MODW)
#define COS64 WSP(const float, WS_ROPE)
#define SIN64 (WSP(const float, WS_ROPE) + 2048)
#define COS32 (WSP(const float, WS_ROPE) + 4096)
#define SIN32 (WSP(const float, WS_ROPE) + 5120)
#define WL(off) ((off) + (l ? W2_SHIFT : (size_t)0))
#define FILLCTR ((GAS unsigned*)(wsg + WS_CTL) + CW_FILL)
#ifndef SLACK_GU
#define SLACK_GU 10
#endif
#ifndef SLACK_WIN
#define SLACK_WIN 12
#endif
#ifndef SLACK_MERGE
#define SLACK_MERGE 18
#endif
#define HLAT WSP(float, WS_H)
#define HCTX (WSP(float, WS_H) + (size_t)TL * DM)

    if (PHT(13) && IN(0)) { PH_BEGIN mod_gemv(F, pto, wsp); rope_tables(F, wsp); for (int rep = 0; rep < NREP(13); ++rep) convert_weights(F, pto, wsp, 0); }
    if (multi) xcd_barrier_census(bar);
    SEAM(0);

    for (int l = 0; l < 2; ++l) {
        const int pb = 1 + 13 * l;
        const int nM2 = l == 0 ? TT / 256 : TL / 256;

        if (PHT(0) && IN(pb + 0)) for (int rep = 0; rep < NREP(0); ++rep) { PH_BEGIN
            norm_phase(F, gptr<const float>(l == 0 ? inaddr(pto, I_X) : (unsigned long long)(wsg + WS_H)), gptr<const float>(l == 0 ? inaddr(pto, I_CTX) : (unsigned long long)(wsg + WS_H + (size_t)TL * DM * 4)), inptr(pto, I_F1N) + l * DM, MODL, 0, 1, WSP(bf16_t, WS_XN), TT,
                       gptr<const float>(l == 0 ? 0ull : (unsigned long long)(wsg + WS_PART)), WSP(const float, WS_MOD) + 4 * MODW + 8 * DM, 0.5f, HCTX); }
        SEAM(pb + 0);
        if (PHT(1) && IN(pb + 1)) for (int rep = 0; rep < NREP(1); ++rep) { PH_BEGIN
            pg8::Gemm g{WSP(bf16_t, WS_XN), WSP(const bf16_t, WL(W_GU1)), DM, DM, DM, 0, 0}; pg8::StaticOrder S; S.init(TT / 256, 2 * FF / 256, F.G, bx, DM);
            pg8::EpiSwiGLU E{WSP(bf16_t, WS_BIG)}; pg8::gemm_phase<pg8::EpiSwiGLU, pg8::StaticOrder, true>(F.lds, g, S, E);
            if (l == 0 && SLACK_GU > 0 && bx >= (TT / 256) * (2 * FF / 256) % F.G && (TT / 256) * (2 * FF / 256) % F.G != 0) slack_fill(F, pto, wsp, FILLCTR, MISC + 8, SLACK_GU); }
        SEAM(pb + 1);
        if (PHT(2) && IN(pb + 2)) { PH_BEGIN
            pg8::Gemm g{WSP(bf16_t, WS_BIG), WSP(const bf16_t, WL(W_D1)), FF, FF, FF, 0, 0}; pg8::SplitOrder S; S.init(64, DM / 256, F.G, bx, FF); S.ks = 4;
            pg8::EpiResid E{gptr<const float>(l == 0 ? inaddr(pto, I_X) : (unsigned long long)(wsg + WS_H)), nullptr, HLAT, MODL, 2, 0.5f, WSP(float, WS_PART)}; pg8::gemm_phase<pg8::EpiResid, pg8::SplitOrder, true>(F.lds, g, S, E); }
        SEAM(pb + 2);
        if (PHT(3) && IN(pb + 3)) { PH_BEGIN norm_phase(F, HLAT, gptr<const float>(l == 0 ? inaddr(pto, I_CTX) : (unsigned long long)(wsg + WS_H + (size_t)TL * DM * 4)), inptr(pto, I_MIXN) + l * DM, MODL, 3, 4, WSP(bf16_t, WS_XN), TT,
                       WSP(const float, WS_PART), MODL + 4 * MODW + 2 * DM, 0.5f, HCTX); }
        SEAM(pb + 3);
        if (PHT(4) && IN(pb + 4)) for (int rep = 0; rep < NREP(4); ++rep) { PH_BEGIN
            pg8::Gemm g{WSP(bf16_t, WS_XN), WSP(const bf16_t, WL(W_IN)), DM, DM, DM, 0, 0}; pg8::WinOrder S; S.init(l == 0 ? TT / 256 : TL / 256, INP / 256, F.G, bx, DM); S.trim = (l != 0);
            pg8::EpiWin E{WSP(bf16_t, WS_PCONV), WSP(bf16_t, WS_PMLA), WSP(bf16_t, WS_PGQA), WSP(bf16_t, WS_PGATE), WSP(float, WS_SSQ), COS64, SIN64};
            pg8::gemm_phase<pg8::EpiWin, pg8::WinOrder, true>(F.lds, g, S, E);
            if (l == 0 && SLACK_WIN > 0 && bx >= (TT / 256) * (INP / 256) % F.G && (TT / 256) * (INP / 256) % F.G != 0) slack_fill(F, pto, wsp, FILLCTR, MISC + 8, SLACK_WIN); }
        SEAM(pb + 4);
        if (PHT(5) && IN(pb + 5)) {
            { PH_BEGIN pg8::Gemm g{WSP(bf16_t, WS_PMLA), WSP(const bf16_t, WL(W_QB)), 1024, 512, 512, 0, 0}; pg8::StaticOrder S; S.init(nM2, 1536 / 256, F.G, bx, 512);
              pg8::EpiMlaQ E{WSP(bf16_t, WS_QMLA), WSP(const float, WS_SSQ), COS32, SIN32}; pg8::gemm_phase<pg8::EpiMlaQ, pg8::StaticOrder, true>(F.lds, g, S, E); }
            { PH_BEGIN pg8::Gemm g{WSP(bf16_t, WS_PMLA) + 512, WSP(const bf16_t, WL(W_KVB)), 1024, 256, 256, 0, 0}; pg8::StaticOrder S; S.init(TT / 256, 2048 / 256, F.G, bx, 256);
              pg8::EpiMlaKV E{WSP(bf16_t, WS_KMLA), WSP(bf16_t, WS_VMLA), WSP(const float, WS_SSQ)}; pg8::gemm_phase<pg8::EpiMlaKV, pg8::StaticOrder, true>(F.lds, g, S, E); }
            { PH_BEGIN krope_phase(F, WSP(const bf16_t, WS_PMLA), WSP(bf16_t, WS_KMLA), COS32, SIN32);
              conv_phase(F, WSP(bf16_t, WS_PCONV), inptr(pto, I_CONVW) + l * 3 * 1024, nM2 * 256); }
        }
        SEAM(pb + 5);
        if (PHT(6) && IN(pb + 6)) for (int rep = 0; rep < NREP(6); ++rep) { PH_BEGIN
            const int nU = l == 0 ? 1088 : 1024;
            bf16_t* QMLA = WSP(bf16_t, WS_QMLA); bf16_t* KMLA = WSP(bf16_t, WS_KMLA); bf16_t* VMLA = WSP(bf16_t, WS_VMLA); bf16_t* PGQA = WSP(bf16_t, WS_PGQA); bf16_t* PCONV = WSP(bf16_t, WS_PCONV);
            const float* sinkp = inptr(pto, I_SINK) + l * 8;
            for (int uix = F.vcu; uix < nU; uix += F.G) {
                if (uix < 512) {
                    const int bh = uix >> 4, qb = uix & 15, b = bh >> 3, h = bh & 7; const long q0 = (long)b * SEQ + qb * 256;
                    att::attn_unit<192, 1536, 1536, 1024, 3072, false, false>(QMLA + q0 * 1536 + h * 192, KMLA + h * 192, VMLA + h * 128, PCONV + q0 * 3072 + 1024 + h * 128,
                        b * SEQ, 64, TL + b * CTXL, 68, 0, 0, 0.f, (char*)lds_raw);
                } else if (uix < 1024) {
                    const int v = uix - 512, bh = v >> 4, qb = v & 15, b = bh >> 3, h = bh & 7, kvh = h >> 2; const long q0 = (long)b * SEQ + qb * 256;
                    const int i0 = qb * 256, klo = i0 >= 128 ? i0 - 128 : 0, khi = i0 + 384 <= SEQ ? i0 + 384 : SEQ;
                    att::attn_unit<128, 1536, 1536, 1536, 3072, true, true>(PGQA + q0 * 1536 + h * 128, PGQA + 1024 + kvh * 128, PGQA + 1280 + kvh * 128, PCONV + q0 * 3072 + 2048 + h * 128,
                        TL + b * CTXL, 4, b * SEQ + klo, 4 + (khi - klo) / 64, i0, klo, sinkp[h] * LOG2E, (char*)lds_raw);
                } else if (uix < 1056) {
                    const int v = uix - 1024, b = v >> 3, h = v & 7; const long q0 = TL + (long)b * CTXL;
                    att::attn_unit<192, 1536, 1536, 1024, 3072, false, false>(QMLA + q0 * 1536 + h * 192, KMLA + h * 192, VMLA + h * 128, PCONV + q0 * 3072 + 1024 + h * 128,
                        TL + b * CTXL, 4, 0, 4, 0, 0, 0.f, (char*)lds_raw);
                } else {
                    const int v = uix - 1056, b = v >> 3, h = v & 7, kvh = h >> 2; const long q0 = TL + (long)b * CTXL;
                    att::attn_unit<128, 1536, 1536, 1536, 3072, false, true>(PGQA + q0 * 1536 + h * 128, PGQA + 1024 + kvh * 128, PGQA + 1280 + kvh * 128, PCONV + q0 * 3072 + 2048 + h * 128,
                        TL + b * CTXL, 4, 0, 4, 0, 0, sinkp[h] * LOG2E, (char*)lds_raw);
                }
            }
        }
        SEAM(pb + 6);
        if (PHT(7) && IN(pb + 7)) for (int rep = 0; rep < NREP(7); ++rep) { PH_BEGIN
            pg8::Gemm g{WSP(bf16_t, WS_PCONV), WSP(const bf16_t, WL(W_BR)), 3072, 1024, 1024, 2048, 4 * MiB}; pg8::MergeOrder S; S.init(nM2, DM / 256, F.G, bx, 1024);
            pg8::EpiMerge E{WSP(const bf16_t, WS_PGATE), WSP(bf16_t, WS_XN)}; pg8::gemm_phase<pg8::EpiMerge, pg8::MergeOrder, true>(F.lds, g, S, E);
            if (l == 0 && SLACK_MERGE > 0 && bx >= (TT / 256) * (DM / 256) % F.G && (TT / 256) * (DM / 256) % F.G != 0) slack_fill(F, pto, wsp, FILLCTR, MISC + 8, SLACK_MERGE); }
        SEAM(pb + 7);
        if (PHT(8) && IN(pb + 8)) { PH_BEGIN
            pg8::Gemm g{WSP(bf16_t, WS_XN), WSP(const bf16_t, WL(W_OUT)), DM, DM, DM, 0, 0}; pg8::SplitOrder S; S.init(64, DM / 256, F.G, bx, DM); S.ks = l == 0 ? 4 : 0;
            pg8::EpiResid E{HLAT, nullptr, HLAT, MODL, 5, 1.0f, gptr<float>(l == 0 ? (unsigned long long)(wsg + WS_PART) : 0ull)}; pg8::gemm_phase<pg8::EpiResid, pg8::SplitOrder, true>(F.lds, g, S, E); }
        SEAM(pb + 8);
        if (PHT(9) && IN(pb + 9)) { PH_BEGIN norm_phase(F, HLAT, HCTX, inptr(pto, I_F2N) + l * DM, MODL, 6, 7, WSP(bf16_t, WS_XN), nM2 * 256,
                       gptr<const float>(l == 0 ? (unsigned long long)(wsg + WS_PART) : 0ull), MODL + 4 * MODW + 5 * DM, 1.0f, HCTX); }
        SEAM(pb + 9);
        if (PHT(10) && IN(pb + 10)) { PH_BEGIN
            pg8::Gemm g{WSP(bf16_t, WS_XN), WSP(const bf16_t, WL(W_GU2)), DM, DM, DM, 0, 0}; pg8::StaticOrder S; S.init(nM2, 2 * FF / 256, F.G, bx, DM);
            pg8::EpiSwiGLU E{WSP(bf16_t, WS_BIG)}; pg8::gemm_phase<pg8::EpiSwiGLU, pg8::StaticOrder, true>(F.lds, g, S, E);
            if (l == 0 && SLACK_GU > 0 && bx >= nM2 * (2 * FF / 256) % F.G && nM2 * (2 * FF / 256) % F.G != 0) slack_fill(F, pto, wsp, FILLCTR, MISC + 8, SLACK_GU); }
        SEAM(pb + 10);
        if (PHT(11) && IN(pb + 11)) { PH_BEGIN
            pg8::Gemm g{WSP(bf16_t, WS_BIG), WSP(const bf16_t, WL(W_D2)), FF, FF, FF, 0, 0}; pg8::SplitOrder S; S.init(64, DM / 256, F.G, bx, FF); S.ks = l == 0 ? 4 : 0;
            pg8::EpiResid E{HLAT, nullptr, HLAT, MODL, 8, 0.5f, gptr<float>(l == 0 ? (unsigned long long)(wsg + WS_PART) : 0ull)}; pg8::gemm_phase<pg8::EpiResid, pg8::SplitOrder, true>(F.lds, g, S, E); }
        SEAM(pb + 11);
        if (PHT(12) && IN(pb + 12)) { if (l == 0) { PH_BEGIN convert_finish(F, pto, wsp, FILLCTR, MISC + 8); } }
        SEAM(pb + 12);
    }
    if (PHT(14) && IN(27)) { PH_BEGIN final_norm(F, HLAT, inptr(pto, I_FINN), gptr<float>(inaddr(pto, 25))); }
#undef IN
#undef SEAM
}

constexpr int N_PHASES = 28;
extern "C" void kernel_launch(void* const* d_in, const int* in_sizes, int n_in, void* d_out, int out_size, void* d_ws, size_t ws_size, hipStream_t stream) {
    static int grid = 0;
    if (grid == 0) {
        if (n_in != 25 || in_sizes[0] != TL * DM || out_size != TL * DM || ws_size < WS_END) {
            fprintf(stderr, "kernel_launch: shape mismatch n_in %d in0 %d out %d ws %zu (need %zu)\n", n_in, n_in > 0 ? in_sizes[0] : -1, out_size, ws_size, (size_t)WS_END); grid = -1; return; }
        int dev = 0, cus = 0;
        if (hipGetDevice(&dev) != hipSuccess || hipDeviceGetAttribute(&cus, hipDeviceAttributeMultiprocessorCount, dev) != hipSuccess) { grid = -1; return; }
        if (hipFuncSetAttribute((const void*)hybrid_fwd, hipFuncAttributeMaxDynamicSharedMemorySize, LDS_BYTES) != hipSuccess) { fprintf(stderr, "kernel_launch: hipFuncSetAttribute failed\n"); grid = -1; return; }
        (void)hipGetLastError();
        grid = cus;
    }
    if (grid < 0) return;
    (void)hipMemsetAsync((char*)d_ws + WS_CTL, 0, CTL_ZERO_BYTES, stream);
    Args a{};
    for (int i = 0; i < 25; ++i) a.in[i] = (const float*)d_in[i];
    a.out = (float*)d_out; a.ws = (unsigned char*)d_ws;
#if MK_ONE_LAUNCH
    a.ph_lo = 0; a.ph_hi = N_PHASES;
    hipLaunchKernelGGL(hybrid_fwd, dim3(grid), dim3(NWAVES * 64), LDS_BYTES, stream, a);
#else
    for (int k = 0; k < N_PHASES; ++k) {
        if (k == 26) continue;
        a.ph_lo = k; a.ph_hi = k + 1;
        hipLaunchKernelGGL(hybrid_fwd, dim3(grid), dim3(NWAVES * 64), LDS_BYTES, stream, a);
    }
#endif
    const hipError_t le = hipPeekAtLastError();
    if (le != hipSuccess) fprintf(stderr, "kernel_launch: launch failed: %s\n", hipGetErrorName(le));
}
```

Measured before the change: 8.188 ms.

## Software-pipeline norm/conv/rope phases, reorder split-K tiles, drop a seam

Several unrelated tweaks to the persistent megakernel. The row-wise norm, final norm, conv and k-rope phases are restructured into double-buffered load/process loops, with loads hoisted ahead of compute, so global memory latency overlaps arithmetic. Split-K context tiles are scheduled first when the tile count divides evenly. The KV GEMM start offset is rotated to balance against the preceding Q GEMM, one inter-phase barrier is skipped on layer 0, and the control zeroing region shrinks. Risks include higher register pressure and correctness hazards from removing a seam.

```diff
diff --git a/kernel.hip b/kernel.hip
--- a/kernel.hip
+++ b/kernel.hip
@@ -25,7 +25,7 @@
 constexpr float LOG2E = 1.4426950408889634f;
 
 constexpr size_t MiB = 1u << 20;
-constexpr size_t WS_CTL = 0, CTL_ZERO_BYTES = 1 * MiB;
+constexpr size_t WS_CTL = 0, CTL_ZERO_BYTES = 64 * 1024;
 constexpr size_t WS_MOD = 1 * MiB;
 constexpr size_t WS_ROPE = WS_MOD + 768 * 1024;
 constexpr size_t WS_SSQ = 2 * MiB;
@@ -88,9 +88,21 @@
     }
     __device__ bool next(int i, Unit& u) const { return tile(i, u); }
 };
+#ifndef CTX_FIRST
+#define CTX_FIRST 1
+#endif
 struct SplitOrder : StaticOrder {
     int ks;
     __device__ bool next(int i, Unit& u) const {
+        if (CTX_FIRST && ks > 0 && nwg % G == 0 && 4 * nN * ks <= G) {
+            const int per = nN * ks, rounds = nwg / G;
+            if (c < 4 * per) {
+                if (i > 0) return i - 1 < rounds ? tile(i - 1, u) : false;
+                const int j = c, r = j % per, kz = r % ks, nts = ntk / ks;
+                Unit t; t.pm = 64 + j / per; t.pn = r / ks; t.z = kz; t.nt = nts; t.k0 = kz * nts * BK; u = t; return true;
+            }
+            return i < rounds ? tile(i, u) : false;
+        }
         const long L = (long)i * G + c;
         if (L < nwg) return tile(i, u);
         const int j = (int)(L - nwg); const int per = nN * (ks > 0 ? ks : 1), r = j % per, kz = r % (ks > 0 ? ks : 1), nts = ntk / (ks > 0 ? ks : 1);
@@ -318,12 +330,18 @@
             const bool lat = u.pm < 64; const bool rowtype = wc < 2;
             const int i0 = 16 * (wc & 1) + 4 * fq, d1base = rowtype ? (16 * wc + 4 * fq) : (16 * wc + 4 * fq + 32);
             const int rpos = (4 * u.pm + 2 * 0 + wr) & 63;
+            f32x4 csv[2][4], snv[2][4];
 #pragma unroll
             for (int ai = 0; ai < 2; ++ai)
 #pragma unroll
+                for (int m = 0; m < 4; ++m) { const int pos = rowtype ? ((rpos + 2 * ai) & 63) : (16 * m + fr); csv[ai][m] = *(const f32x4*)(cos64 + pos * 32 + i0); snv[ai][m] = *(const f32x4*)(sin64 + pos * 32 + i0); }
+            asm volatile("" ::: "memory");
+#pragma unroll
+            for (int ai = 0; ai < 2; ++ai)
+#pragma unroll
                 for (int m = 0; m < 4; ++m) {
-                    f32x4 cs = (f32x4){1.f, 1.f, 1.f, 1.f}, sn = (f32x4){0.f, 0.f, 0.f, 0.f};
-                    if (lat) { const int pos = rowtype ? ((rpos + 2 * ai) & 63) : (16 * m + fr); cs = *(const f32x4*)(cos64 + pos * 32 + i0); sn = *(const f32x4*)(sin64 + pos * 32 + i0); }
+                    f32x4 cs = csv[ai][m], sn = snv[ai][m];
+                    if (!lat) { cs = (f32x4){1.f, 1.f, 1.f, 1.f}; sn = (f32x4){0.f, 0.f, 0.f, 0.f}; }
                     bf16_t* rowp = pgqa + (size_t)(u.pm * BM + ai * HALF + wr * 64 + m * 16 + fr) * 1536 + (2 * (pn - 16)) * 128 + d1base;
 #pragma unroll
                     for (int bj = 0; bj < 2; ++bj) { const f32x4 x1 = acc[ai][bj][m][0], x2 = acc[ai][bj][m][1];
@@ -352,12 +370,16 @@
     __device__ __forceinline__ void operator()(AccRef acc, const Unit& u, int wr, int wc, int fr, int fq) const {
         const int pn = u.pn; const bool lat = u.pm < 64;
         const int rpos = (4 * u.pm + wr) & 63;
-        float rq[2][4];
+        float rq[2][4]; f32x4 sq0[2][4], sq1[2][4];
 #pragma unroll
         for (int ai = 0; ai < 2; ++ai)
 #pragma unroll
-            for (int m = 0; m < 4; ++m) { const int row = u.pm * BM + ai * HALF + wr * 64 + m * 16 + fr;
-                const f32x4 s0 = *(const f32x4*)(ssq + (size_t)row * 16), s1 = *(const f32x4*)(ssq + (size_t)row * 16 + 4);
+            for (int m = 0; m < 4; ++m) { const int row = u.pm * BM + ai * HALF + wr * 64 + m * 16 + fr; sq0[ai][m] = *(const f32x4*)(ssq + (size_t)row * 16); sq1[ai][m] = *(const f32x4*)(ssq + (size_t)row * 16 + 4); }
+        asm volatile("" ::: "memory");
+#pragma unroll
+        for (int ai = 0; ai < 2; ++ai)
+#pragma unroll
+            for (int m = 0; m < 4; ++m) { const f32x4 s0 = sq0[ai][m], s1 = sq1[ai][m];
                 rq[ai][m] = __builtin_amdgcn_rsqf(((s0[0] + s0[1]) + (s0[2] + s0[3]) + (s1[0] + s1[1]) + (s1[2] + s1[3])) * (1.0f / 512.0f) + EPS); }
         if (pn < 4) {
 #pragma unroll
@@ -390,13 +412,16 @@
     bf16_t* KM; bf16_t* VM; const float* ssq;
     __device__ __forceinline__ void operator()(AccRef acc, const Unit& u, int wr, int wc, int fr, int fq) const {
         const int h = u.pn;
-        float rk[2][4];
+        float rk[2][4]; f32x4 sk[2][4];
 #pragma unroll
         for (int ai = 0; ai < 2; ++ai)
 #pragma unroll
-            for (int m = 0; m < 4; ++m) { const int row = u.pm * BM + ai * HALF + wr * 64 + m * 16 + fr;
-                const f32x4 s0 = *(const f32x4*)(ssq + (size_t)row * 16 + 8);
-                rk[ai][m] = __builtin_amdgcn_rsqf(((s0[0] + s0[1]) + (s0[2] + s0[3])) * (1.0f / 256.0f) + EPS); }
+            for (int m = 0; m < 4; ++m) { const int row = u.pm * BM + ai * HALF + wr * 64 + m * 16 + fr; sk[ai][m] = *(const f32x4*)(ssq + (size_t)row * 16 + 8); }
+        asm volatile("" ::: "memory");
+#pragma unroll
+        for (int ai = 0; ai < 2; ++ai)
+#pragma unroll
+            for (int m = 0; m < 4; ++m) rk[ai][m] = __builtin_amdgcn_rsqf(((sk[ai][m][0] + sk[ai][m][1]) + (sk[ai][m][2] + sk[ai][m][3])) * (1.0f / 256.0f) + EPS);
 #pragma unroll
         for (int ai = 0; ai < 2; ++ai)
 #pragma unroll
@@ -422,7 +447,8 @@
 #pragma unroll
                 for (int mm = 0; mm < 2; ++mm) { const int m = mh * 2 + mm; const size_t row = (size_t)(u.pm * BM + ai * HALF + wr * 64 + m * 16 + fr);
 #pragma unroll
-                    for (int bj = 0; bj < 2; ++bj) { const bf16_t* gp = gate + row * 6144 + u.z * 2048 + col0 + bj * HALF; ga[mm][bj] = *(const u32x4*)gp; gb[mm][bj] = ga[mm][bj]; if (u.z < 2) gb[mm][bj] = *(const u32x4*)(gp + 2048); } }
+                    for (int bj = 0; bj < 2; ++bj) { const bf16_t* gp = gate + row * 6144 + u.z * 2048 + col0 + bj * HALF; ga[mm][bj] = *(const u32x4*)gp;
+                        gb[mm][bj] = *(const u32x4*)(gp + (u.z < 2 ? 2048 : 0)); } }
                 asm volatile("" ::: "memory");
 #pragma unroll
                 for (int mm = 0; mm < 2; ++mm) { const int m = mh * 2 + mm; const size_t row = (size_t)(u.pm * BM + ai * HALF + wr * 64 + m * 16 + fr);
@@ -817,79 +843,165 @@
                                            const float* part, const float* fgate, float fcoef, float* hctx_out) {
     const Frame F = fresh(F0);
     const int gw = F.vcu * NWAVES + F.wave, NGW = F.G * NWAVES;
-    for (int row = gw; row < nrows; row += NGW) {
-        const float* src = row < TL ? src_lat + (size_t)row * DM : src_ctx + (size_t)(row - TL) * DM;
-        const int mrow = row < TL ? (row >> 12) : 4;
-        const float* sh = modl + (size_t)mrow * MODW + ishift * DM; const float* sc = modl + (size_t)mrow * MODW + iscale * DM;
+    if (NGW % 4 == 0 && SEQ % (NGW / 4) == 0) {
+        const int wpb = NGW / 4, b = gw / wpb, wi = gw - b * wpb, nI = SEQ / wpb;
+        const float* sh = modl + (size_t)b * MODW + ishift * DM; const float* sc = modl + (size_t)b * MODW + iscale * DM;
+        f32x4 gm[8], sv[8];
+        { f32x4 g_[8], s_[8];
+#pragma unroll
+          for (int j = 0; j < 8; ++j) { const int c = 256 * j + 4 * F.lane; g_[j] = *(const f32x4*)(gain + c); s_[j] = *(const f32x4*)(sc + c); sv[j] = *(const f32x4*)(sh + c); }
+          asm volatile("" ::: "memory");
+#pragma unroll
+          for (int j = 0; j < 8; ++j) gm[j] = g_[j] * (s_[j] + 1.0f); }
+        const float* s0p = src_lat + ((size_t)b * SEQ + wi) * DM + 4 * F.lane; bf16_t* x0p = XN + ((size_t)b * SEQ + wi) * DM + 4 * F.lane;
+#define NP_LOAD(V, i) do { const float* sp_ = s0p + (size_t)(i) * wpb * DM; _Pragma("unroll") for (int j = 0; j < 8; ++j) V[j] = *(const f32x4*)(sp_ + 256 * j); } while (0)
+#define NP_PROC(V, i) do { float ss_ = 0.f; _Pragma("unroll") for (int j = 0; j < 8; ++j) ss_ += (V[j][0] * V[j][0] + V[j][1] * V[j][1]) + (V[j][2] * V[j][2] + V[j][3] * V[j][3]); \
+        const float r_ = 1.0f / sqrtf(wave_sum(ss_, F.lane) * (1.0f / DM) + EPS); bf16_t* xp_ = x0p + (size_t)(i) * wpb * DM; \
+        _Pragma("unroll") for (int j = 0; j < 8; ++j) { const f32x4 y = (V[j] * r_) * gm[j] + sv[j]; u32x2 w; w.x = pk2(y[0], y[1]); w.y = pk2(y[2], y[3]); *(u32x2*)(xp_ + 256 * j) = w; } } while (0)
+        f32x4 vA[8], vB[8];
+        NP_LOAD(vA, 0);
+        for (int i = 0; i < nI; i += 2) {
+            if (i + 1 < nI) NP_LOAD(vB, i + 1);
+            NP_PROC(vA, i);
+            if (i + 1 >= nI) break;
+            if (i + 2 < nI) NP_LOAD(vA, i + 2);
+            NP_PROC(vB, i + 1);
+        }
+#undef NP_LOAD
+#undef NP_PROC
+    } else {
+        for (int row = gw; row < TL; row += NGW) {
+            const float* src = src_lat + (size_t)row * DM; const int mrow = row >> 12;
+            const float* sh = modl + (size_t)mrow * MODW + ishift * DM; const float* sc = modl + (size_t)mrow * MODW + iscale * DM;
+            f32x4 v[8]; float ss = 0.f;
+#pragma unroll
+            for (int j = 0; j < 8; ++j) { v[j] = *(const f32x4*)(src + 256 * j + 4 * F.lane); ss += (v[j][0] * v[j][0] + v[j][1] * v[j][1]) + (v[j][2] * v[j][2] + v[j][3] * v[j][3]); }
+            const float r = 1.0f / sqrtf(wave_sum(ss, F.lane) * (1.0f / DM) + EPS);
+#pragma unroll
+            for (int j = 0; j < 8; ++j) { const int c = 256 * j + 4 * F.lane; const f32x4 g = *(const f32x4*)(gain + c), s1 = *(const f32x4*)(sc + c), s0 = *(const f32x4*)(sh + c);
+                const f32x4 y = (v[j] * r) * g * (s1 + 1.0f) + s0;
+                u32x2 w; w.x = pk2(y[0], y[1]); w.y = pk2(y[2], y[3]); *(u32x2*)(XN + (size_t)row * DM + c) = w; }
+        }
+    }
+    for (int row = TL + gw; row < nrows; row += NGW) {
+        const float* src = src_ctx + (size_t)(row - TL) * DM + 4 * F.lane;
+        const float* sh = modl + (size_t)4 * MODW + ishift * DM + 4 * F.lane; const float* sc = modl + (size_t)4 * MODW + iscale * DM + 4 * F.lane;
         f32x4 v[8]; float ss = 0.f;
-        if (part != nullptr && row >= TL) {
-            const float* pr = part + (size_t)(row - TL) * DM;
-#pragma unroll
-            for (int j = 0; j < 8; ++j) { const int c = 256 * j + 4 * F.lane;
-                const f32x4 p = (*(const f32x4*)(pr + c) + *(const f32x4*)(pr + (size_t)TC * DM + c)) + (*(const f32x4*)(pr + (size_t)2 * TC * DM + c) + *(const f32x4*)(pr + (size_t)3 * TC * DM + c));
-                v[j] = *(const f32x4*)(src + c) + (*(const f32x4*)(fgate + c) * fcoef) * p;
-                *(f32x4*)(hctx_out + (size_t)(row - TL) * DM + c) = v[j];
-                ss += (v[j][0] * v[j][0] + v[j][1] * v[j][1]) + (v[j][2] * v[j][2] + v[j][3] * v[j][3]); }
+        if (part != nullptr) {
+            const float* pr = part + (size_t)(row - TL) * DM + 4 * F.lane; float* ho = hctx_out + (size_t)(row - TL) * DM + 4 * F.lane;
+#pragma unroll
+            for (int hf = 0; hf < 2; ++hf) {
+                f32x4 s_[4], p0[4], p1[4], p2[4], p3[4], g_[4];
+#pragma unroll
+                for (int jj = 0; jj < 4; ++jj) { const int c = 256 * (hf * 4 + jj);
+                    s_[jj] = *(const f32x4*)(src + c); p0[jj] = *(const f32x4*)(pr + c); p1[jj] = *(const f32x4*)(pr + (size_t)TC * DM + c);
+                    p2[jj] = *(const f32x4*)(pr + (size_t)2 * TC * DM + c); p3[jj] = *(const f32x4*)(pr + (size_t)3 * TC * DM + c); g_[jj] = *(const f32x4*)(fgate + 4 * F.lane + c); }
+                asm volatile("" ::: "memory");
+#pragma unroll
+                for (int jj = 0; jj < 4; ++jj) { const int j = hf * 4 + jj; const f32x4 p = (p0[jj] + p1[jj]) + (p2[jj] + p3[jj]);
+                    v[j] = s_[jj] + (g_[jj] * fcoef) * p;
+                    *(f32x4*)(ho + 256 * j) = v[j];
+                    ss += (v[j][0] * v[j][0] + v[j][1] * v[j][1]) + (v[j][2] * v[j][2] + v[j][3] * v[j][3]); }
+                asm volatile("" ::: "memory");
+            }
         } else {
 #pragma unroll
-        for (int j = 0; j < 8; ++j) { v[j] = *(const f32x4*)(src + 256 * j + 4 * F.lane); ss += (v[j][0] * v[j][0] + v[j][1] * v[j][1]) + (v[j][2] * v[j][2] + v[j][3] * v[j][3]); }
+            for (int j = 0; j < 8; ++j) { v[j] = *(const f32x4*)(src + 256 * j); ss += (v[j][0] * v[j][0] + v[j][1] * v[j][1]) + (v[j][2] * v[j][2] + v[j][3] * v[j][3]); }
         }
         const float r = 1.0f / sqrtf(wave_sum(ss, F.lane) * (1.0f / DM) + EPS);
-#pragma unroll
-        for (int j = 0; j < 8; ++j) { const int c = 256 * j + 4 * F.lane; const f32x4 g = *(const f32x4*)(gain + c), s1 = *(const f32x4*)(sc + c), s0 = *(const f32x4*)(sh + c);
-            const f32x4 y = (v[j] * r) * g * (s1 + 1.0f) + s0;
-            u32x2 w; w.x = pk2(y[0], y[1]); w.y = pk2(y[2], y[3]); *(u32x2*)(XN + (size_t)row * DM + c) = w; }
+        f32x4 g[8], s1[8], s0[8];
+#pragma unroll
+        for (int j = 0; j < 8; ++j) { g[j] = *(const f32x4*)(gain + 4 * F.lane + 256 * j); s1[j] = *(const f32x4*)(sc + 256 * j); s0[j] = *(const f32x4*)(sh + 256 * j); }
+        asm volatile("" ::: "memory");
+#pragma unroll
+        for (int j = 0; j < 8; ++j) { const f32x4 y = (v[j] * r) * g[j] * (s1[j] + 1.0f) + s0[j];
+            u32x2 w; w.x = pk2(y[0], y[1]); w.y = pk2(y[2], y[3]); *(u32x2*)(XN + (size_t)row * DM + 4 * F.lane + 256 * j) = w; }
     }
 }
 __device__ __forceinline__ void final_norm(const Frame& F0, const float* H, const float* gain, float* out) {
     const Frame F = fresh(F0);
     const int gw = F.vcu * NWAVES + F.wave, NGW = F.G * NWAVES;
-    for (int row = gw; row < TL; row += NGW) {
-        const float* src = H + (size_t)row * DM; f32x4 v[8]; float ss = 0.f;
-#pragma unroll
-        for (int j = 0; j < 8; ++j) { v[j] = *(const f32x4*)(src + 256 * j + 4 * F.lane); ss += (v[j][0] * v[j][0] + v[j][1] * v[j][1]) + (v[j][2] * v[j][2] + v[j][3] * v[j][3]); }
-        const float r = 1.0f / sqrtf(wave_sum(ss, F.lane) * (1.0f / DM) + EPS);
-#pragma unroll
-        for (int j = 0; j < 8; ++j) { const int c = 256 * j + 4 * F.lane; const f32x4 g = *(const f32x4*)(gain + c); *(f32x4*)(out + (size_t)row * DM + c) = (v[j] * r) * g; }
-    }
+    f32x4 gv[8];
+#pragma unroll
+    for (int j = 0; j < 8; ++j) gv[j] = *(const f32x4*)(gain + 256 * j + 4 * F.lane);
+    const int nI = (TL - gw + NGW - 1) / NGW;
+    const float* s0p = H + (size_t)gw * DM + 4 * F.lane; float* o0p = out + (size_t)gw * DM + 4 * F.lane;
+#define FN_LOAD(V, i) do { const float* sp_ = s0p + (size_t)(i) * NGW * DM; _Pragma("unroll") for (int j = 0; j < 8; ++j) V[j] = *(const f32x4*)(sp_ + 256 * j); } while (0)
+#define FN_PROC(V, i) do { float ss_ = 0.f; _Pragma("unroll") for (int j = 0; j < 8; ++j) ss_ += (V[j][0] * V[j][0] + V[j][1] * V[j][1]) + (V[j][2] * V[j][2] + V[j][3] * V[j][3]); \
+        const float r_ = 1.0f / sqrtf(wave_sum(ss_, F.lane) * (1.0f / DM) + EPS); float* op_ = o0p + (size_t)(i) * NGW * DM; \
+        _Pragma("unroll") for (int j = 0; j < 8; ++j) *(f32x4*)(op_ + 256 * j) = (V[j] * r_) * gv[j]; } while (0)
+    f32x4 vA[8], vB[8];
+    if (nI > 0) {
+        FN_LOAD(vA, 0);
+        for (int i = 0; i < nI; i += 2) {
+            if (i + 1 < nI) FN_LOAD(vB, i + 1);
+            FN_PROC(vA, i);
+            if (i + 1 >= nI) break;
+            if (i + 2 < nI) FN_LOAD(vA, i + 2);
+            FN_PROC(vB, i + 1);
+        }
+    }
+#undef FN_LOAD
+#undef FN_PROC
 }
 __device__ __forceinline__ void conv_phase(const Frame& F0, bf16_t* P, const float* cw, int nrows) {
     const Frame F = fresh(F0);
     const int gw = F.vcu * NWAVES + F.wave, NGW = F.G * NWAVES;
-    for (int item = gw; item < nrows * 2; item += NGW) {
-        const int row = item >> 1, ch0 = (item & 1) * 512 + F.lane * 8;
-        bool first, last; if (row < TL) { const int t = row & (SEQ - 1); first = t == 0; last = t == SEQ - 1; } else { const int t = (row - TL) & (CTXL - 1); first = t == 0; last = t == CTXL - 1; }
-        const bf16_t* rp = P + (size_t)row * 3072 + ch0;
-        const u32x4 gb = *(const u32x4*)rp, gc0 = *(const u32x4*)(rp + 1024), v0 = *(const u32x4*)(rp + 2048);
-        u32x4 gcm = (u32x4){0u, 0u, 0u, 0u}, vm = gcm, gcp = gcm, vp = gcm;
-        if (!first) { gcm = *(const u32x4*)(rp - 3072 + 1024); vm = *(const u32x4*)(rp - 3072 + 2048); }
-        if (!last) { gcp = *(const u32x4*)(rp + 3072 + 1024); vp = *(const u32x4*)(rp + 3072 + 2048); }
-        const f32x4 w0a = *(const f32x4*)(cw + ch0), w0b = *(const f32x4*)(cw + ch0 + 4), w1a = *(const f32x4*)(cw + 1024 + ch0), w1b = *(const f32x4*)(cw + 1024 + ch0 + 4),
-                    w2a = *(const f32x4*)(cw + 2048 + ch0), w2b = *(const f32x4*)(cw + 2048 + ch0 + 4);
-        u32x4 o;
-#pragma unroll
-        for (int q = 0; q < 4; ++q) {
-            const float wl0 = q < 2 ? w0a[2 * q] : w0b[2 * q - 4], wh0 = q < 2 ? w0a[2 * q + 1] : w0b[2 * q - 3];
-            const float wl1 = q < 2 ? w1a[2 * q] : w1b[2 * q - 4], wh1 = q < 2 ? w1a[2 * q + 1] : w1b[2 * q - 3];
-            const float wl2 = q < 2 ? w2a[2 * q] : w2b[2 * q - 4], wh2 = q < 2 ? w2a[2 * q + 1] : w2b[2 * q - 3];
-            const float lo = bflo(gb[q]) * (wl0 * bflo(gcm[q]) * bflo(vm[q]) + wl1 * bflo(gc0[q]) * bflo(v0[q]) + wl2 * bflo(gcp[q]) * bflo(vp[q]));
-            const float hi = bfhi(gb[q]) * (wh0 * bfhi(gcm[q]) * bfhi(vm[q]) + wh1 * bfhi(gc0[q]) * bfhi(v0[q]) + wh2 * bfhi(gcp[q]) * bfhi(vp[q]));
-            o[q] = pk2(lo, hi);
-        }
-        *(u32x4*)(P + (size_t)row * 3072 + ch0) = o;
-    }
+    if ((NGW & 1) != 0) return;
+    const int ch0 = (gw & 1) * 512 + F.lane * 8;
+    const f32x4 w0a = *(const f32x4*)(cw + ch0), w0b = *(const f32x4*)(cw + ch0 + 4), w1a = *(const f32x4*)(cw + 1024 + ch0), w1b = *(const f32x4*)(cw + 1024 + ch0 + 4),
+                w2a = *(const f32x4*)(cw + 2048 + ch0), w2b = *(const f32x4*)(cw + 2048 + ch0 + 4);
+    struct Item { u32x4 gb, gc0, v0, gcm, vm, gcp, vp; };
+    const int nit = nrows * 2;
+#define CV_LOADI(I, item) do { const int row_ = (item) >> 1; bool first_, last_; \
+        if (row_ < TL) { const int t_ = row_ & (SEQ - 1); first_ = t_ == 0; last_ = t_ == SEQ - 1; } else { const int t_ = (row_ - TL) & (CTXL - 1); first_ = t_ == 0; last_ = t_ == CTXL - 1; } \
+        const bf16_t* rp_ = P + (size_t)row_ * 3072 + ch0; I.gb = *(const u32x4*)rp_; I.gc0 = *(const u32x4*)(rp_ + 1024); I.v0 = *(const u32x4*)(rp_ + 2048); \
+        I.gcm = (u32x4){0u, 0u, 0u, 0u}; I.vm = I.gcm; I.gcp = I.gcm; I.vp = I.gcm; \
+        if (!first_) { I.gcm = *(const u32x4*)(rp_ - 3072 + 1024); I.vm = *(const u32x4*)(rp_ - 3072 + 2048); } \
+        if (!last_) { I.gcp = *(const u32x4*)(rp_ + 3072 + 1024); I.vp = *(const u32x4*)(rp_ + 3072 + 2048); } } while (0)
+#define CV_PROCI(I, item) do { u32x4 o_; _Pragma("unroll") for (int q = 0; q < 4; ++q) { \
+            const float wl0 = q < 2 ? w0a[2 * q] : w0b[2 * q - 4], wh0 = q < 2 ? w0a[2 * q + 1] : w0b[2 * q - 3]; \
+            const float wl1 = q < 2 ? w1a[2 * q] : w1b[2 * q - 4], wh1 = q < 2 ? w1a[2 * q + 1] : w1b[2 * q - 3]; \
+            const float wl2 = q < 2 ? w2a[2 * q] : w2b[2 * q - 4], wh2 = q < 2 ? w2a[2 * q + 1] : w2b[2 * q - 3]; \
+            const float lo_ = bflo(I.gb[q]) * (wl0 * bflo(I.gcm[q]) * bflo(I.vm[q]) + wl1 * bflo(I.gc0[q]) * bflo(I.v0[q]) + wl2 * bflo(I.gcp[q]) * bflo(I.vp[q])); \
+            const float hi_ = bfhi(I.gb[q]) * (wh0 * bfhi(I.gcm[q]) * bfhi(I.vm[q]) + wh1 * bfhi(I.gc0[q]) * bfhi(I.v0[q]) + wh2 * bfhi(I.gcp[q]) * bfhi(I.vp[q])); \
+            o_[q] = pk2(lo_, hi_); } \
+        *(u32x4*)(P + (size_t)((item) >> 1) * 3072 + ch0) = o_; } while (0)
+    Item A, B;
+    int item = gw;
+    if (item < nit) {
+        CV_LOADI(A, item);
+        for (;;) {
+            const int itB = item + NGW; const bool hB = itB < nit;
+            if (hB) CV_LOADI(B, itB);
+            CV_PROCI(A, item);
+            if (!hB) break;
+            item = itB + NGW; const bool hA = item < nit;
+            if (hA) CV_LOADI(A, item);
+            CV_PROCI(B, itB);
+            if (!hA) break;
+        }
+    }
+#undef CV_LOADI
+#undef CV_PROCI
 }
 __device__ __forceinline__ void krope_phase(const Frame& F0, const bf16_t* PMLA, bf16_t* KM, const float* cos32, const float* sin32) {
     const Frame F = fresh(F0);
     const int gw = F.vcu * NWAVES + F.wave, NGW = F.G * NWAVES; const int d = F.lane;
-    for (int row = gw; row < TT; row += NGW) {
-        const float x = bf2f(PMLA[(size_t)row * 1024 + 768 + d]); const float y = shflx(x, 16, d);
-        float o = x;
-        if (row < TL) { const int t = row & (SEQ - 1); const int pos = d < 32 ? (t >> 6) : (t & 63); const float c = cos32[pos * 16 + (d & 15)], s = sin32[pos * 16 + (d & 15)];
-            o = (d & 16) ? (y * s + x * c) : (x * c - y * s); }
-        const bf16_t ob = (bf16_t)f2bf(o);
-#pragma unroll
-        for (int h = 0; h < 8; ++h) KM[(size_t)row * 1536 + h * 192 + 128 + d] = ob;
+    for (int row0 = gw; row0 < TT; row0 += 4 * NGW) {
+        float x[4];
+#pragma unroll
+        for (int k = 0; k < 4; ++k) { const int row = row0 + k * NGW; x[k] = bf2f(PMLA[(size_t)(row < TT ? row : TT - 1) * 1024 + 768 + d]); }
+        asm volatile("" ::: "memory");
+#pragma unroll
+        for (int k = 0; k < 4; ++k) { const int row = row0 + k * NGW; if (row >= TT) break;
+            const float y = shflx(x[k], 16, d);
+            float o = x[k];
+            if (row < TL) { const int t = row & (SEQ - 1); const int pos = d < 32 ? (t >> 6) : (t & 63); const float c = cos32[pos * 16 + (d & 15)], s = sin32[pos * 16 + (d & 15)];
+                o = (d & 16) ? (y * s + x[k] * c) : (x[k] * c - y * s); }
+            const bf16_t ob = (bf16_t)f2bf(o);
+#pragma unroll
+            for (int h = 0; h < 8; ++h) KM[(size_t)row * 1536 + h * 192 + 128 + d] = ob; }
     }
 }
 
@@ -973,7 +1085,7 @@
         if (PHT(5) && IN(pb + 5)) {
             { PH_BEGIN pg8::Gemm g{WSP(bf16_t, WS_PMLA), WSP(const bf16_t, WL(W_QB)), 1024, 512, 512, 0, 0}; pg8::StaticOrder S; S.init(nM2, 1536 / 256, F.G, bx, 512);
               pg8::EpiMlaQ E{WSP(bf16_t, WS_QMLA), WSP(const float, WS_SSQ), COS32, SIN32}; pg8::gemm_phase<pg8::EpiMlaQ, pg8::StaticOrder, true>(F.lds, g, S, E); }
-            { PH_BEGIN pg8::Gemm g{WSP(bf16_t, WS_PMLA) + 512, WSP(const bf16_t, WL(W_KVB)), 1024, 256, 256, 0, 0}; pg8::StaticOrder S; S.init(TT / 256, 2048 / 256, F.G, bx, 256);
+            { PH_BEGIN pg8::Gemm g{WSP(bf16_t, WS_PMLA) + 512, WSP(const bf16_t, WL(W_KVB)), 1024, 256, 256, 0, 0}; pg8::StaticOrder S; S.init(TT / 256, 2048 / 256, F.G, (bx + F.G - (nM2 * (1536 / 256)) % F.G) % F.G, 256);
               pg8::EpiMlaKV E{WSP(bf16_t, WS_KMLA), WSP(bf16_t, WS_VMLA), WSP(const float, WS_SSQ)}; pg8::gemm_phase<pg8::EpiMlaKV, pg8::StaticOrder, true>(F.lds, g, S, E); }
             { PH_BEGIN krope_phase(F, WSP(const bf16_t, WS_PMLA), WSP(bf16_t, WS_KMLA), COS32, SIN32);
               conv_phase(F, WSP(bf16_t, WS_PCONV), inptr(pto, I_CONVW) + l * 3 * 1024, nM2 * 256); }
@@ -1025,9 +1137,9 @@
         if (PHT(11) && IN(pb + 11)) { PH_BEGIN
             pg8::Gemm g{WSP(bf16_t, WS_BIG), WSP(const bf16_t, WL(W_D2)), FF, FF, FF, 0, 0}; pg8::SplitOrder S; S.init(64, DM / 256, F.G, bx, FF); S.ks = l == 0 ? 4 : 0;
             pg8::EpiResid E{HLAT, nullptr, HLAT, MODL, 8, 0.5f, gptr<float>(l == 0 ? (unsigned long long)(wsg + WS_PART) : 0ull)}; pg8::gemm_phase<pg8::EpiResid, pg8::SplitOrder, true>(F.lds, g, S, E); }
-        SEAM(pb + 11);
+        if (l != 0) SEAM(pb + 11);
         if (PHT(12) && IN(pb + 12)) { if (l == 0) { PH_BEGIN convert_finish(F, pto, wsp, FILLCTR, MISC + 8); } }
-        SEAM(pb + 12);
+        if (l == 0) SEAM(pb + 12);
     }
     if (PHT(14) && IN(27)) { PH_BEGIN final_norm(F, HLAT, inptr(pto, I_FINN), gptr<float>(inaddr(pto, 25))); }
 #undef IN
```

After: 7.984 ms (median of 2 runs). -2.5%, faster.
